# Kernel optimization log

Measured on AMD Instinct MI355X. Metric: run time of the kernel, lower is better.

Reference implementation:

```python
"""Hybrid bidirectional encoder trunk, two layers, applied with shared weights to two request batches.

Inputs: x_prompt (BATCH, SEQ, D_MODEL), x_sample (DEC_BATCH, DEC_SEQ, D_MODEL), plus per-layer weights.
Outputs: (y_prompt (BATCH, SEQ, D_MODEL), y_sample (DEC_BATCH, DEC_SEQ, D_MODEL)).
Even layers: one combined input projection split into bidirectional gated linear attention (GLA, chunked,
low-rank decay gates, 4 heads) and FNet Fourier mixing (4 channel groups), concatenated into one output projection.
Odd layers: grouped-query softmax attention with QK RMS-norm and 2-D axial rotary positions, 128-query blocks.
Every layer is followed by a SwiGLU FFN; all sub-layers are pre-RMSNorm residual.
"""
import jax, jax.numpy as jnp
from jax import lax
import numpy as np

D_MODEL = 1024
BATCH = 8
SEQ = 4096
DEPTH = 2
DEC_BATCH = 8
DEC_SEQ = 2048

GRID_W = 64
NORM_EPS = 1e-6
GLA_HEADS = 4
GLA_DK = 64
GLA_DV = 128
GLA_RANK = 16
GLA_GATE_NORM = 16.0
GLA_CHUNK = 64
FNET_GROUPS = 4
FNET_GW = 128
ATTN_HEADS = 8
KV_HEADS = 2
HEAD_DIM = 128
ROPE_THETA = 10000.0
Q_BLOCK = 128
FFN_HIDDEN = -(-8 * D_MODEL // (3 * 256)) * 256
AB_IN = 2 * GLA_HEADS * GLA_DK + 2 * GLA_HEADS * GLA_DV + 2 * GLA_RANK + FNET_GROUPS * FNET_GW
AB_OUT = GLA_HEADS * GLA_DV + FNET_GROUPS * FNET_GW
C_IN = (ATTN_HEADS + 2 * KV_HEADS) * HEAD_DIM


def rms_norm(x, gain):
    xf = x.astype(jnp.float32)
    y = xf * lax.rsqrt(jnp.mean(xf * xf, axis=-1, keepdims=True) + NORM_EPS)
    return (y * gain.astype(jnp.float32)).astype(x.dtype)


def gla_direction(q, k, v, g):
    b_, s_, h_, dk = q.shape
    dv = v.shape[-1]
    n = s_ // GLA_CHUNK
    qc = q.reshape(b_, n, GLA_CHUNK, h_, dk)
    kc = k.reshape(b_, n, GLA_CHUNK, h_, dk)
    vc = v.reshape(b_, n, GLA_CHUNK, h_, dv)
    gc = g.reshape(b_, n, GLA_CHUNK, h_, dk)
    bcum = jnp.cumsum(gc, axis=2)
    q_in = qc * jnp.exp(bcum)
    k_in = kc * jnp.exp(-bcum)
    lower = jnp.tril(jnp.ones((GLA_CHUNK, GLA_CHUNK), dtype=bool))
    att = jnp.where(lower, jnp.einsum('bnihd,bnjhd->bnhij', q_in, k_in), 0.0)
    o_intra = jnp.einsum('bnhij,bnjhe->bnihe', att, vc)
    b_last = bcum[:, :, -1]
    d_state = jnp.einsum('bnjhd,bnjhe->bnhde', kc * jnp.exp(b_last[:, :, None] - bcum), vc)

    def step(state, inp):
        ds, dec = inp
        return dec[..., None] * state + ds, state

    init = jnp.zeros((b_, h_, dk, dv), jnp.float32)
    _, s_prev = lax.scan(step, init, (jnp.moveaxis(d_state, 1, 0), jnp.moveaxis(jnp.exp(b_last), 1, 0)))
    s_prev = jnp.moveaxis(s_prev, 0, 1)
    o_inter = jnp.einsum('bnihd,bnhde->bnihe', q_in, s_prev)
    return (o_intra + o_inter).reshape(b_, s_, h_, dv)


def ab_mixer(x, norm_g, w_in, up_f, bias_f, up_b, bias_b, out_g, w_out):
    b_, s_, _ = x.shape
    f32 = jnp.float32
    h = rms_norm(x, norm_g)
    sizes = [GLA_HEADS * GLA_DK, GLA_HEADS * GLA_DK, GLA_HEADS * GLA_DV, GLA_HEADS * GLA_DV, GLA_RANK, GLA_RANK]
    cuts = [int(c) for c in np.cumsum(sizes)]
    q, k, v, r, lf, lb, f = jnp.split(h @ w_in, cuts, axis=-1)
    q = q.astype(f32).reshape(b_, s_, GLA_HEADS, GLA_DK) * (GLA_DK ** -0.5)
    k = k.astype(f32).reshape(b_, s_, GLA_HEADS, GLA_DK)
    v = v.astype(f32).reshape(b_, s_, GLA_HEADS, GLA_DV)
    g_f = (jax.nn.log_sigmoid(lf.astype(f32) @ up_f.astype(f32) + bias_f.astype(f32)) / GLA_GATE_NORM).reshape(b_, s_, GLA_HEADS, GLA_DK)
    g_b = (jax.nn.log_sigmoid(lb.astype(f32) @ up_b.astype(f32) + bias_b.astype(f32)) / GLA_GATE_NORM).reshape(b_, s_, GLA_HEADS, GLA_DK)
    o_f = gla_direction(q, k, v, g_f)
    o_b = jnp.flip(gla_direction(jnp.flip(q, 1), jnp.flip(k, 1), jnp.flip(v, 1), jnp.flip(g_b, 1)), 1)
    o = rms_norm(o_f + o_b, out_g).reshape(b_, s_, GLA_HEADS * GLA_DV) * jax.nn.silu(r.astype(f32))
    fg = f.astype(f32).reshape(b_, s_, FNET_GROUPS, FNET_GW)
    fo = jnp.real(jnp.fft.fft2(fg, axes=(1, 3), norm='ortho')).reshape(b_, s_, FNET_GROUPS * FNET_GW)
    mixed = jnp.concatenate([o, fo], axis=-1).astype(x.dtype) @ w_out
    return x + mixed


def axial_angles(s_):
    rows = s_ // GRID_W
    row_idx = jnp.repeat(jnp.arange(rows), GRID_W).astype(jnp.float32)
    col_idx = jnp.tile(jnp.arange(GRID_W), rows).astype(jnp.float32)
    half = HEAD_DIM // 2
    inv = ROPE_THETA ** (-jnp.arange(0, half, 2, dtype=jnp.float32) / half)
    return row_idx[:, None] * inv[None, :], col_idx[:, None] * inv[None, :]


def rope_rotate(x, ang):
    m = ang.shape[-1]
    x1, x2 = x[..., :m], x[..., m:]
    c = jnp.cos(ang)[:, None, :]
    s = jnp.sin(ang)[:, None, :]
    return jnp.concatenate([x1 * c - x2 * s, x2 * c + x1 * s], axis=-1)


def apply_axial_rope(x, ang_row, ang_col):
    half = HEAD_DIM // 2
    xf = x.astype(jnp.float32)
    out = jnp.concatenate([rope_rotate(xf[..., :half], ang_row), rope_rotate(xf[..., half:], ang_col)], axis=-1)
    return out.astype(x.dtype)


def c_mixer(x, norm_g, w_in, qn_g, kn_g, w_out):
    b_, s_, _ = x.shape
    h = rms_norm(x, norm_g)
    q, k, v = jnp.split(h @ w_in, [ATTN_HEADS * HEAD_DIM, (ATTN_HEADS + KV_HEADS) * HEAD_DIM], axis=-1)
    q = rms_norm(q.reshape(b_, s_, ATTN_HEADS, HEAD_DIM), qn_g)
    k = rms_norm(k.reshape(b_, s_, KV_HEADS, HEAD_DIM), kn_g)
    v = v.reshape(b_, s_, KV_HEADS, HEAD_DIM)
    ang_row, ang_col = axial_angles(s_)
    q = apply_axial_rope(q, ang_row, ang_col)
    k = apply_axial_rope(k, ang_row, ang_col)
    group = ATTN_HEADS // KV_HEADS
    nblk = s_ // Q_BLOCK
    qb = jnp.moveaxis(q.reshape(b_, nblk, Q_BLOCK, KV_HEADS, group, HEAD_DIM), 1, 0)
    scale = HEAD_DIM ** -0.5

    def block(qblk):
        sc = jnp.einsum('bqkgd,bskd->bkgqs', qblk, k).astype(jnp.float32) * scale
        pr = jax.nn.softmax(sc, axis=-1).astype(v.dtype)
        return jnp.einsum('bkgqs,bskd->bqkgd', pr, v)

    o = lax.map(block, qb)
    o = jnp.moveaxis(o, 0, 1).reshape(b_, s_, ATTN_HEADS * HEAD_DIM)
    return x + o @ w_out


def swiglu_ffn(x, norm_g, w_gate, w_up, w_down):
    h = rms_norm(x, norm_g)
    return x + (jax.nn.silu(h @ w_gate) * (h @ w_up)) @ w_down


def trunk(x, ab_norm, ab_w_in, gla_up_f, gla_bias_f, gla_up_b, gla_bias_b, gla_out_norm, ab_w_out,
          c_norm, c_w_in, c_q_norm, c_k_norm, c_w_out, ffn_norm, ffn_w_gate, ffn_w_up, ffn_w_down):
    for i in range(DEPTH):
        j = i // 2
        if i % 2 == 0:
            x = ab_mixer(x, ab_norm[j], ab_w_in[j], gla_up_f[j], gla_bias_f[j], gla_up_b[j], gla_bias_b[j],
                         gla_out_norm[j], ab_w_out[j])
        else:
            x = c_mixer(x, c_norm[j], c_w_in[j], c_q_norm[j], c_k_norm[j], c_w_out[j])
        x = swiglu_ffn(x, ffn_norm[i], ffn_w_gate[i], ffn_w_up[i], ffn_w_down[i])
    return x


def setup_inputs(seed: int = 0) -> dict:
    key = jax.random.key(seed)
    ks = jax.random.split(key, 24)
    ne = (DEPTH + 1) // 2
    no = DEPTH // 2
    f32 = jnp.float32

    def nrm(k, shape, scale):
        return jax.random.normal(k, shape, f32) * scale

    def gain(k, shape):
        return 1.0 + 0.01 * jax.random.normal(k, shape, f32)

    return {
        'x_prompt': nrm(ks[0], (BATCH, SEQ, D_MODEL), 1.0),
        'x_sample': nrm(ks[1], (DEC_BATCH, DEC_SEQ, D_MODEL), 1.0),
        'ab_norm': gain(ks[2], (ne, D_MODEL)),
        'ab_w_in': nrm(ks[3], (ne, D_MODEL, AB_IN), D_MODEL ** -0.5),
        'gla_up_f': nrm(ks[4], (ne, GLA_RANK, GLA_HEADS * GLA_DK), GLA_RANK ** -0.5),
        'gla_bias_f': nrm(ks[5], (ne, GLA_HEADS * GLA_DK), 0.1),
        'gla_up_b': nrm(ks[6], (ne, GLA_RANK, GLA_HEADS * GLA_DK), GLA_RANK ** -0.5),
        'gla_bias_b': nrm(ks[7], (ne, GLA_HEADS * GLA_DK), 0.1),
        'gla_out_norm': gain(ks[8], (ne, GLA_DV)),
        'ab_w_out': nrm(ks[9], (ne, AB_OUT, D_MODEL), AB_OUT ** -0.5),
        'c_norm': gain(ks[10], (no, D_MODEL)),
        'c_w_in': nrm(ks[11], (no, D_MODEL, C_IN), D_MODEL ** -0.5),
        'c_q_norm': gain(ks[12], (no, HEAD_DIM)),
        'c_k_norm': gain(ks[13], (no, HEAD_DIM)),
        'c_w_out': nrm(ks[14], (no, ATTN_HEADS * HEAD_DIM, D_MODEL), (ATTN_HEADS * HEAD_DIM) ** -0.5),
        'ffn_norm': gain(ks[15], (DEPTH, D_MODEL)),
        'ffn_w_gate': nrm(ks[16], (DEPTH, D_MODEL, FFN_HIDDEN), D_MODEL ** -0.5),
        'ffn_w_up': nrm(ks[17], (DEPTH, D_MODEL, FFN_HIDDEN), D_MODEL ** -0.5),
        'ffn_w_down': nrm(ks[18], (DEPTH, FFN_HIDDEN, D_MODEL), FFN_HIDDEN ** -0.5),
    }


def reference(x_prompt, x_sample, ab_norm, ab_w_in, gla_up_f, gla_bias_f, gla_up_b, gla_bias_b, gla_out_norm,
              ab_w_out, c_norm, c_w_in, c_q_norm, c_k_norm, c_w_out, ffn_norm, ffn_w_gate, ffn_w_up, ffn_w_down):
    y_prompt = trunk(x_prompt, ab_norm, ab_w_in, gla_up_f, gla_bias_f, gla_up_b, gla_bias_b, gla_out_norm, ab_w_out,
                     c_norm, c_w_in, c_q_norm, c_k_norm, c_w_out, ffn_norm, ffn_w_gate, ffn_w_up, ffn_w_down)
    y_sample = trunk(x_sample, ab_norm, ab_w_in, gla_up_f, gla_bias_f, gla_up_b, gla_bias_b, gla_out_norm, ab_w_out,
                     c_norm, c_w_in, c_q_norm, c_k_norm, c_w_out, ffn_norm, ffn_w_gate, ffn_w_up, ffn_w_down)
    return (y_prompt, y_sample)
```

## Files before the change

### kernel.hip

```cpp
#include <hip/hip_runtime.h>
#include <hip/hip_cooperative_groups.h>
#include <cstdio>
#include <cstdint>
namespace cg = cooperative_groups;
#define DEVI __device__ __forceinline__
namespace pg8 {
#define PG8_LAS __attribute__((address_space(3)))
typedef unsigned short bf16_t;
typedef short bf16x8 __attribute__((ext_vector_type(8)));
typedef float f32x4 __attribute__((ext_vector_type(4)));
typedef unsigned u32x4 __attribute__((ext_vector_type(4)));
constexpr int BM = 256, BK = 64, HALF = 128, HTB = HALF * BK * 2  , STAGE_BYTES = 8 * HTB, NXCD = 8, WGM = 8;

__host__ __device__ __forceinline__ int lds_byte(int r, int c) { const int st = (r >> 4) * 2 + (c >> 5), rr = r & 15, cc = c & 31, ob = rr * 64 + cc * 2; return st * 1024 + (ob ^ (((ob >> 9) & 1) << 5)); }
__host__ __device__ __forceinline__ void stage_rc(int b, int& R, int& C) { const int st = b / 1024, sb = b % 1024, swz = sb ^ (((sb >> 9) & 1) << 5); R = (st >> 1) * 16 + swz / 64; C = (st & 1) * 32 + (swz % 64) / 2; }
__host__ __device__ __forceinline__ int perm32(int rho) { const int n = rho >> 4, i = rho & 15; return 8 * (i >> 2) + 4 * n + (i & 3); }

struct Unit { int pm, pn; };
struct Gemm { const bf16_t* A; const bf16_t* Bt; int M, N, K; };

struct StaticOrder {
    int nM, nN, nwg, G, c;
    __host__ __device__ void init(int M, int N, int G_, int c_) { nM = M / BM; nN = N / BM; nwg = nM * nN; G = G_; c = c_; }
    __host__ __device__ bool next(int i, Unit& u) const {
        const long L = (long)i * G + c; if (L >= nwg) return false;
        int wgid = (int)L; { const int q = nwg / NXCD, r = nwg % NXCD, xcd = wgid % NXCD, off = wgid / NXCD; wgid = (xcd < r ? xcd * (q + 1) : r * (q + 1) + (xcd - r) * q) + off; }
        const int nig = WGM * nN, gid = wgid / nig, fm = gid * WGM, gsz = (nM - fm) < WGM ? (nM - fm) : WGM;
        u.pm = fm + ((wgid % nig) % gsz); u.pn = (wgid % nig) / gsz; return true;
    }
    __device__ __forceinline__ void a_ready(const Unit&) const {}
    __device__ __forceinline__ void done(const Unit&) const {}
};

__device__ __forceinline__ unsigned cvt_pk_bf16(float lo, float hi) { unsigned r; asm volatile("v_cvt_pk_bf16_f32 %0, %1, %2" : "=v"(r) : "v"(lo), "v"(hi)); return r; }
template <class Epi, class Sched, bool ALIGN_EPI = false, bool SP2 = false>
__device__ __forceinline__ void gemm_phase(PG8_LAS unsigned char* lds, const Gemm g, const Sched& S, const Epi& E) {
    int tid_ = threadIdx.x; asm volatile("" : "+v"(tid_));
    const int tid = tid_, wid = __builtin_amdgcn_readfirstlane(tid >> 6), lane = tid & 63, wr = wid >> 2, wc = wid & 3, fr = lane & 15, fq = lane >> 4;
    const int K = g.K, nt = K / BK;
    unsigned voffA[2], voffB[2];
#pragma unroll
    for (int i = 0; i < 2; ++i) { int R, C; stage_rc(tid * 16 + i * 8192, R, C); const int Rb = Epi::PERM ? ((R & ~31) + perm32(R & 31)) : R;
        voffA[i] = (unsigned)(R * K + C) * 2u; voffB[i] = (unsigned)(Rb * K + C) * 2u; }
    const size_t kstep = (size_t)(BK * 2);
    const size_t hstep = (size_t)HALF * K * 2;
    const size_t tstep = 2 * hstep;
    const unsigned ldsw = (unsigned)wid * 1024u;
    const int aoff = lds_byte(wr * 64 + fr, fq * 8), boff = lds_byte(wc * 32 + fr, fq * 8);
#define PG8_SA(b, h) (((b) * 2 + (h)) * HTB)
#define PG8_SB(b, h) ((4 + (b) * 2 + (h)) * HTB)
#define PG8_STAGE(bufoff, gbase, voff) do { _Pragma("unroll") for (int _i = 0; _i < 2; ++_i) \
        __builtin_amdgcn_global_load_lds((const unsigned*)((const char*)(gbase) + (voff)[_i]), (PG8_LAS unsigned*)(lds + (bufoff) + ldsw + _i * 8192), 16, 0, 0); } while (0)
#define PG8_LDA(dst, b, h) do { _Pragma("unroll") for (int m = 0; m < 4; ++m) _Pragma("unroll") for (int k = 0; k < 2; ++k) dst[m][k] = *(const PG8_LAS bf16x8*)(lds + PG8_SA(b, h) + aoff + m * 2048 + k * 1024); } while (0)
#define PG8_LDB(dst, b, h) do { _Pragma("unroll") for (int n = 0; n < 2; ++n) _Pragma("unroll") for (int k = 0; k < 2; ++k) dst[n][k] = *(const PG8_LAS bf16x8*)(lds + PG8_SB(b, h) + boff + n * 2048 + k * 1024); } while (0)
#define PG8_MMA(ai, bj, At, Bt) do { __builtin_amdgcn_s_setprio(1); _Pragma("unroll") for (int m = 0; m < 4; ++m) _Pragma("unroll") for (int n = 0; n < 2; ++n) _Pragma("unroll") for (int k = 0; k < 2; ++k) \
        acc[ai][bj][m][n] = __builtin_amdgcn_mfma_f32_16x16x32_bf16(Bt[n][k], At[m][k], acc[ai][bj][m][n], 0, 0, 0); __builtin_amdgcn_s_setprio(0); } while (0)
#define PG8_WAIT_V(n) asm volatile("s_waitcnt vmcnt(" #n ")" ::: "memory")
#define PG8_WAIT_L(n) asm volatile("s_waitcnt lgkmcnt(" #n ")" ::: "memory")
#define PG8_BAR __builtin_amdgcn_s_barrier()
#define PG8_SCHED __builtin_amdgcn_sched_barrier(0)
    Unit cur, nxt; int ui = 0;
    if (!S.next(0, cur)) return;
    f32x4 acc[2][2][4][2];
#pragma unroll
    for (int a = 0; a < 2; ++a)
#pragma unroll
        for (int b = 0; b < 2; ++b)
#pragma unroll
            for (int m = 0; m < 4; ++m)
#pragma unroll
                for (int n = 0; n < 2; ++n) acc[a][b][m][n] = (f32x4){0.f, 0.f, 0.f, 0.f};
    bf16x8 At[4][2], B0[2][2], B1[2][2];
    const char* cA = (const char*)g.A + (size_t)cur.pm * tstep; const char* cB = (const char*)g.Bt + (size_t)cur.pn * tstep;
    S.a_ready(cur);
    if constexpr (SP2) {
        PG8_STAGE(PG8_SB(0, 0), cB, voffB); PG8_STAGE(PG8_SB(0, 1), cB + hstep, voffB); PG8_STAGE(PG8_SA(0, 0), cA, voffA); PG8_STAGE(PG8_SA(0, 1), cA + hstep, voffA);
        if (wr == 1) PG8_BAR;
        PG8_WAIT_V(2); PG8_BAR;
        PG8_STAGE(PG8_SB(1, 0), cB + kstep, voffB); PG8_STAGE(PG8_SA(1, 0), cA + kstep, voffA); PG8_STAGE(PG8_SB(1, 1), cB + hstep + kstep, voffB);
        PG8_WAIT_V(6); PG8_BAR;
    } else {
        PG8_STAGE(PG8_SB(0, 0), cB, voffB); PG8_STAGE(PG8_SA(0, 0), cA, voffA); PG8_STAGE(PG8_SB(0, 1), cB + hstep, voffB); PG8_STAGE(PG8_SA(0, 1), cA + hstep, voffA);
        if (wr == 1) PG8_BAR;
        PG8_WAIT_V(4); PG8_BAR;
        PG8_STAGE(PG8_SB(1, 0), cB + kstep, voffB); PG8_STAGE(PG8_SA(1, 0), cA + kstep, voffA); PG8_STAGE(PG8_SB(1, 1), cB + hstep + kstep, voffB);
        PG8_WAIT_V(6); PG8_BAR;
    }
    for (;;) {
        const bool has_next = S.next(ui + 1, nxt);
        const char* nA = has_next ? (const char*)g.A + (size_t)nxt.pm * tstep : cA; const char* nB = has_next ? (const char*)g.Bt + (size_t)nxt.pn * tstep : cB;
        for (int t = 0; t < nt; t += 2) {
            const bool last = (t == nt - 2);
            const char* a1 = cA + (size_t)(t + 1) * kstep;
            const char* a2 = last ? nA : cA + (size_t)(t + 2) * kstep; const char* b2 = last ? nB : cB + (size_t)(t + 2) * kstep;
            const char* a3 = a2 + kstep; const char* b3 = b2 + kstep;
            if (last && has_next) S.a_ready(nxt);
            if constexpr (SP2) {
            PG8_LDB(B0, 0, 0); PG8_LDB(B1, 0, 1); PG8_SCHED; PG8_LDA(At, 0, 0); PG8_STAGE(PG8_SA(1, 1), a1 + hstep, voffA);
            PG8_WAIT_V(8); PG8_WAIT_L(0); PG8_BAR; PG8_MMA(0, 0, At, B0); PG8_MMA(0, 1, At, B1); PG8_BAR; PG8_SCHED;
            PG8_LDA(At, 0, 1); PG8_STAGE(PG8_SB(0, 0), b2, voffB); PG8_STAGE(PG8_SB(0, 1), b2 + hstep, voffB); PG8_STAGE(PG8_SA(0, 0), a2, voffA);
            PG8_WAIT_V(8); PG8_WAIT_L(0); PG8_BAR; PG8_MMA(1, 0, At, B0); PG8_MMA(1, 1, At, B1); PG8_BAR; PG8_SCHED;
            PG8_LDB(B0, 1, 0); PG8_LDB(B1, 1, 1); PG8_SCHED; PG8_LDA(At, 1, 0); PG8_STAGE(PG8_SA(0, 1), a2 + hstep, voffA);
            PG8_WAIT_V(8); PG8_WAIT_L(0); PG8_BAR; PG8_MMA(0, 0, At, B0); PG8_MMA(0, 1, At, B1); PG8_BAR; PG8_SCHED;
            PG8_LDA(At, 1, 1); PG8_STAGE(PG8_SB(1, 0), b3, voffB); PG8_STAGE(PG8_SB(1, 1), b3 + hstep, voffB); PG8_STAGE(PG8_SA(1, 0), a3, voffA);
            PG8_WAIT_V(8); PG8_WAIT_L(0); PG8_BAR; PG8_MMA(1, 0, At, B0); PG8_MMA(1, 1, At, B1); PG8_BAR; PG8_SCHED;
            } else {
            PG8_LDB(B0, 0, 0); PG8_SCHED; PG8_LDA(At, 0, 0); PG8_STAGE(PG8_SA(1, 1), a1 + hstep, voffA);
            PG8_WAIT_L(8); PG8_BAR; PG8_WAIT_L(0); PG8_MMA(0, 0, At, B0); PG8_BAR; PG8_SCHED;
            PG8_LDB(B1, 0, 1); PG8_STAGE(PG8_SB(0, 0), b2, voffB);
            PG8_BAR; PG8_WAIT_L(0); PG8_MMA(0, 1, At, B1); PG8_BAR;
            PG8_LDA(At, 0, 1); PG8_STAGE(PG8_SA(0, 0), a2, voffA);
            PG8_BAR; PG8_WAIT_L(0); PG8_MMA(1, 0, At, B0); PG8_BAR; PG8_SCHED;
            PG8_STAGE(PG8_SB(0, 1), b2 + hstep, voffB);
            PG8_WAIT_V(6); PG8_BAR; PG8_MMA(1, 1, At, B1); PG8_BAR;
            PG8_LDB(B0, 1, 0); PG8_SCHED; PG8_LDA(At, 1, 0); PG8_STAGE(PG8_SA(0, 1), a2 + hstep, voffA);
            PG8_WAIT_L(8); PG8_BAR; PG8_WAIT_L(0); PG8_MMA(0, 0, At, B0); PG8_BAR; PG8_SCHED;
            PG8_LDB(B1, 1, 1); PG8_STAGE(PG8_SB(1, 0), b3, voffB);
            PG8_BAR; PG8_WAIT_L(0); PG8_MMA(0, 1, At, B1); PG8_BAR;
            PG8_LDA(At, 1, 1); PG8_STAGE(PG8_SA(1, 0), a3, voffA);
            PG8_BAR; PG8_WAIT_L(0); PG8_MMA(1, 0, At, B0); PG8_BAR; PG8_SCHED;
            PG8_STAGE(PG8_SB(1, 1), b3 + hstep, voffB);
            PG8_WAIT_V(6); PG8_BAR; PG8_MMA(1, 1, At, B1); PG8_BAR;
            }
        }
        if constexpr (ALIGN_EPI) { if (wr == 0) PG8_BAR; }
        if constexpr (!Epi::AFTER_DRAIN) { E(acc, cur, wr, wc, fr, fq); S.done(cur); }
        if (!has_next) break;
#pragma unroll
        for (int a = 0; a < 2; ++a)
#pragma unroll
            for (int b = 0; b < 2; ++b)
#pragma unroll
                for (int m = 0; m < 4; ++m)
#pragma unroll
                    for (int n = 0; n < 2; ++n) acc[a][b][m][n] = (f32x4){0.f, 0.f, 0.f, 0.f};
        cur = nxt; cA = nA; cB = nB; ++ui;
        if constexpr (ALIGN_EPI) { if (wr == 1) PG8_BAR; }
    }
    PG8_WAIT_V(0);
    if constexpr (!ALIGN_EPI) { if (wr == 0) PG8_BAR; }
    PG8_BAR;
    if constexpr (Epi::AFTER_DRAIN) { E.fused(acc, cur, wr, wc, fr, fq, lds, wid, lane); S.done(cur); }
#undef PG8_SA
#undef PG8_SB
#undef PG8_STAGE
#undef PG8_LDA
#undef PG8_LDB
#undef PG8_MMA
#undef PG8_WAIT_V
#undef PG8_WAIT_L
#undef PG8_BAR
#undef PG8_SCHED
}
}

typedef unsigned short bf16_t;
typedef short bf16x8 __attribute__((ext_vector_type(8)));
typedef float f32x4 __attribute__((ext_vector_type(4)));
typedef float f32x16 __attribute__((ext_vector_type(16)));
typedef unsigned u32x4 __attribute__((ext_vector_type(4)));
typedef unsigned u32x2 __attribute__((ext_vector_type(2)));
typedef float f32x2_t __attribute__((ext_vector_type(2)));
typedef __bf16 bf16x2_t __attribute__((ext_vector_type(2)));

constexpr int TP = 32768, TS = 16384, TT = TP + TS, DM = 1024, FFH = 2816, SP = 4096, SS = 2048;
constexpr float EPS = 1e-6f;
constexpr size_t MiB = 1u << 20;
constexpr size_t WS_CTL = 0, CTL_BYTES = 64 * 1024;
constexpr size_t WS_ROPE = 1 * MiB;
constexpr size_t WS_W_AB1 = 2 * MiB;
constexpr size_t WS_W_FT = 6 * MiB;
constexpr size_t WS_W_ABO = 8 * MiB;
constexpr size_t WS_W_GU0 = 10 * MiB;
constexpr size_t WS_W_D0 = 21 * MiB;
constexpr size_t WS_W_QKV = 27 * MiB;
constexpr size_t WS_W_CO = 30 * MiB;
constexpr size_t WS_W_GU1 = 32 * MiB;
constexpr size_t WS_W_D1 = 43 * MiB;
constexpr size_t WS_DEC = 49 * MiB;
constexpr size_t WS_C4 = 51 * MiB, WS_S4 = 67 * MiB;
constexpr size_t WS_C2 = 83 * MiB, WS_S2 = 87 * MiB;
constexpr size_t WS_PCP = 91 * MiB, WS_PSP = 107 * MiB;
constexpr size_t WS_PCS = 123 * MiB, WS_PSS = 131 * MiB;
constexpr size_t WS_SSQ = 1 * MiB + 256 * 1024;
constexpr size_t WS_XBA = 51 * MiB;
constexpr size_t WS_XBB = 147 * MiB;
constexpr size_t WS_H = WS_XBB;
constexpr size_t WS_BIG = 243 * MiB;
constexpr size_t WS_QKVR = WS_BIG;
constexpr size_t WS_G = WS_BIG + 144 * MiB;
constexpr size_t WS_FOLDF = WS_BIG;
constexpr size_t WS_FOLDG = WS_BIG + 4 * MiB;
constexpr size_t WS_ACT = WS_BIG;
constexpr size_t WS_Q = WS_BIG, WS_K = WS_BIG + 96 * MiB, WS_V = WS_BIG + 120 * MiB, WS_AO = WS_BIG + 144 * MiB;
constexpr size_t WS_END = WS_BIG + 264 * MiB;
constexpr size_t OUT_YTPC = 0, OUT_YTPS = 32 * MiB, OUT_YTSC = 64 * MiB, OUT_YTSS = 80 * MiB, OUT_DST = 96 * MiB;

DEVI float bf2f(bf16_t x) { return __uint_as_float(((unsigned)x) << 16); }
DEVI unsigned pk2(float lo, float hi) { f32x2_t v = {lo, hi}; bf16x2_t b = __builtin_convertvector(v, bf16x2_t); return __builtin_bit_cast(unsigned, b); }
DEVI bf16_t f2bf(float f) { return (bf16_t)(pk2(f, 0.f) & 0xffffu); }
DEVI u32x4 pk8(f32x4 a, f32x4 b) { u32x4 w; w.x = pk2(a[0], a[1]); w.y = pk2(a[2], a[3]); w.z = pk2(b[0], b[1]); w.w = pk2(b[2], b[3]); return w; }
DEVI float wave_sum(float v) {
#pragma unroll
    for (int o = 1; o < 64; o <<= 1) v += __shfl_xor(v, o);
    return v;
}
DEVI float logsig(float z) { return fminf(z, 0.f) - log1pf(__expf(-fabsf(z))); }
DEVI float silu(float z) { return z / (1.f + __expf(-z)); }

enum { EM_AB1, EM_AB1T, EM_FNETP, EM_FNETS, EM_RESIN, EM_RES, EM_GLU, EM_QKV };
template <int MODE, bool NEXT = false> struct Epi {
    static constexpr bool PERM = true, AFTER_DRAIN = false;
    bf16_t* O0; bf16_t* O1; bf16_t* O2; float* F0; const float* X0; const float* X1; const float* B0; const float* B1;
    const float* SQI; float* SQO; bf16_t* XBN; const float* GN;
    DEVI float rstd_of(int row) const { return rsqrtf(SQI[row] * (1.f / 1024.f) + EPS); }
    DEVI void operator()(const f32x4 (&acc)[2][2][4][2], const pg8::Unit& u, int wr, int wc, int fr, int fq) const {
        const int rbase = u.pm * 256 + wr * 64 + fr, cb = wc * 32 + 8 * fq;
        f32x4 ga[2][2];
        if constexpr (NEXT) {
#pragma unroll
            for (int bj = 0; bj < 2; ++bj) { ga[bj][0] = *(const f32x4*)(GN + u.pn * 256 + bj * 128 + cb); ga[bj][1] = *(const f32x4*)(GN + u.pn * 256 + bj * 128 + cb + 4); } }
        if constexpr (MODE == EM_AB1T) {
#pragma unroll
            for (int bj = 0; bj < 2; ++bj) { const f32x4 s0 = *(const f32x4*)(SQI + u.pn * 256 + bj * 128 + cb), s1 = *(const f32x4*)(SQI + u.pn * 256 + bj * 128 + cb + 4);
#pragma unroll
                for (int j = 0; j < 4; ++j) { ga[bj][0][j] = rsqrtf(s0[j] * (1.f / 1024.f) + EPS); ga[bj][1][j] = rsqrtf(s1[j] * (1.f / 1024.f) + EPS); } } }
        float rsv[2][4];
        if constexpr (MODE == EM_AB1 || MODE == EM_GLU || MODE == EM_QKV) {
#pragma unroll
            for (int ai = 0; ai < 2; ++ai)
#pragma unroll
                for (int m = 0; m < 4; ++m) rsv[ai][m] = SQI[rbase + ai * 128 + m * 16];
#pragma unroll
            for (int ai = 0; ai < 2; ++ai)
#pragma unroll
                for (int m = 0; m < 4; ++m) rsv[ai][m] = rsqrtf(rsv[ai][m] * (1.f / 1024.f) + EPS);
        }
#pragma unroll
        for (int ai = 0; ai < 2; ++ai)
#pragma unroll
            for (int m = 0; m < 4; ++m) {
                const int row = rbase + ai * 128 + m * 16;
                float rs = 1.f, ssq = 0.f;
                if constexpr (MODE == EM_AB1 || MODE == EM_GLU || MODE == EM_QKV) rs = rsv[ai][m];
                if constexpr (MODE == EM_GLU) {
                    const f32x4 g0 = acc[ai][0][m][0] * rs, g1 = acc[ai][0][m][1] * rs, u0 = acc[ai][1][m][0] * rs, u1 = acc[ai][1][m][1] * rs;
                    f32x4 a, b;
#pragma unroll
                    for (int j = 0; j < 4; ++j) { a[j] = silu(g0[j]) * u0[j]; b[j] = silu(g1[j]) * u1[j]; }
                    *(u32x4*)(O0 + (size_t)row * FFH + u.pn * 128 + cb) = pk8(a, b);
                } else {
#pragma unroll
                    for (int bj = 0; bj < 2; ++bj) {
                        f32x4 v0 = acc[ai][bj][m][0] * rs, v1 = acc[ai][bj][m][1] * rs;
                        const int c = bj * 128 + cb;
                        if constexpr (MODE == EM_AB1T) { v0 = v0 * ga[bj][0]; v1 = v1 * ga[bj][1]; }
                        if constexpr (MODE == EM_AB1) {
                            if (u.pn < 6) { *(u32x4*)(O0 + (size_t)row * 1536 + u.pn * 256 + c) = pk8(v0, v1); }
                            else { const int dir = u.pn - 6; const float* bias = dir ? B1 : B0;
                                const f32x4 b0 = *(const f32x4*)(bias + c), b1 = *(const f32x4*)(bias + c + 4);
                                f32x4 a, b;
#pragma unroll
                                for (int j = 0; j < 4; ++j) { a[j] = logsig(v0[j] + b0[j]) * 0.0625f; b[j] = logsig(v1[j] + b1[j]) * 0.0625f; }
                                float* gp = F0 + (size_t)row * 512 + dir * 256 + c; *(f32x4*)gp = a; *(f32x4*)(gp + 4) = b; }
                        } else if constexpr (MODE == EM_AB1T) {
                            const int cc = row, t0 = u.pn * 256;
                            bf16_t* dst;
                            if (t0 < TP) { const int b = t0 >> 12, s = (t0 & 4095) + c; dst = O0 + (size_t)(cc >> 9) * (4096 * 4096) + (size_t)(b * 512 + (cc & 511)) * 4096 + s; }
                            else { const int tt = t0 - TP, b = tt >> 11, s = (tt & 2047) + c; dst = O1 + (size_t)(cc >> 9) * (4096 * 2048) + (size_t)(b * 512 + (cc & 511)) * 2048 + s; }
                            *(u32x4*)dst = pk8(v0, v1);
                        } else if constexpr (MODE == EM_FNETP) {
                            *(u32x4*)(O0 + ((size_t)(u.pn >> 1) * 2048 + row) * 512 + (u.pn & 1) * 256 + c) = pk8(v0, v1);
                        } else if constexpr (MODE == EM_FNETS) {
                            *(u32x4*)(O0 + ((size_t)(u.pn >> 1) * 1024 + row) * 512 + (u.pn & 1) * 256 + c) = pk8(v0, v1);
                        } else if constexpr (MODE == EM_RESIN) {
                            const float* xp = (row < TP ? X0 + (size_t)row * 1024 : X1 + (size_t)(row - TP) * 1024) + u.pn * 256 + c;
                            float* op = F0 + (size_t)row * 1024 + u.pn * 256 + c;
                            const f32x4 x0 = *(const f32x4*)xp + v0, x1 = *(const f32x4*)(xp + 4) + v1;
                            *(f32x4*)op = x0; *(f32x4*)(op + 4) = x1;
                            if constexpr (NEXT) { ssq += (x0[0] * x0[0] + x0[1] * x0[1]) + (x0[2] * x0[2] + x0[3] * x0[3]) + (x1[0] * x1[0] + x1[1] * x1[1]) + (x1[2] * x1[2] + x1[3] * x1[3]);
                                *(u32x4*)(XBN + (size_t)row * 1024 + u.pn * 256 + c) = pk8(x0 * ga[bj][0], x1 * ga[bj][1]); }
                        } else if constexpr (MODE == EM_RES) {
                            float* op = F0 + (size_t)row * 1024 + u.pn * 256 + c;
                            const f32x4 x0 = *(const f32x4*)op + v0, x1 = *(const f32x4*)(op + 4) + v1;
                            *(f32x4*)op = x0; *(f32x4*)(op + 4) = x1;
                            if constexpr (NEXT) { ssq += (x0[0] * x0[0] + x0[1] * x0[1]) + (x0[2] * x0[2] + x0[3] * x0[3]) + (x1[0] * x1[0] + x1[1] * x1[1]) + (x1[2] * x1[2] + x1[3] * x1[3]);
                                *(u32x4*)(XBN + (size_t)row * 1024 + u.pn * 256 + c) = pk8(x0 * ga[bj][0], x1 * ga[bj][1]); }
                        } else if constexpr (MODE == EM_QKV) {
                            bf16_t* dst;
                            if (u.pn < 4) dst = O0 + (size_t)row * 1024 + u.pn * 256 + c;
                            else if (u.pn == 4) dst = O1 + (size_t)row * 256 + c;
                            else dst = O2 + (size_t)row * 256 + c;
                            *(u32x4*)dst = pk8(v0, v1);
                        }
                    }
                    if constexpr (NEXT) { ssq += __shfl_xor(ssq, 16); ssq += __shfl_xor(ssq, 32); if (fq == 0) atomicAdd(SQO + row, ssq); }
                }
            }
    }
};

DEVI void p_fold(const float* win, const float* upf, const float* upb, float* FF, float* FG, float* tab, int gw, int NGW, int lane) {
    if (threadIdx.x < 128) tab[threadIdx.x] = cospif((float)threadIdx.x * (1.f / 64.f));
    __syncthreads();
    for (int it = gw; it < 1024 * 16; it += NGW) {
        const int k = it >> 4, cb = it & 15, cc = cb * 64 + lane, part = cc >> 9, g = (cc >> 7) & 3, l = cc & 127;
        const float* wr = win + (size_t)k * 2080 + 1568 + g * 128;
        const int sh = part ? 96 : 0;
        float acc = 0.f;
#pragma unroll 8
        for (int w = 0; w < 128; ++w) acc += wr[w] * tab[(w * l + sh) & 127];
        FF[(size_t)k * 1024 + cc] = acc;
    }
    for (int it = gw; it < 1024 * 8; it += NGW) {
        const int k = it >> 3, nb = it & 7, n = nb * 64 + lane, dir = n >> 8, nn = n & 255;
        const float* wr = win + (size_t)k * 2080 + 1536 + dir * 16;
        const float* up = dir ? upb : upf;
        float acc = 0.f;
#pragma unroll
        for (int r = 0; r < 16; ++r) acc += wr[r] * up[r * 256 + nn];
        FG[(size_t)k * 512 + n] = acc;
    }
    __syncthreads();
}
DEVI void p_dft(bf16_t* C, bf16_t* Sn, int S, int logS, int gt, int NGT) {
    const int lri = logS - 3;
    const long total = (long)(S / 2) << lri;
    const float nrm = rsqrtf((float)S * 128.f), xs = 2.f / (float)S;
    for (long it = gt; it < 2 * total; it += NGT) {
        const int part = it >= total; const long i2 = part ? it - total : it;
        const int k = (int)(i2 >> lri), s0 = (int)(i2 & ((1 << lri) - 1)) * 8;
        float v[8];
#pragma unroll
        for (int j = 0; j < 8; ++j) { const int idx = (k * (s0 + j)) & (S - 1); const float x = (float)idx * xs; v[j] = (part ? sinpif(x) : cospif(x)) * nrm; }
        u32x4 w; w.x = pk2(v[0], v[1]); w.y = pk2(v[2], v[3]); w.z = pk2(v[4], v[5]); w.w = pk2(v[6], v[7]);
        *(u32x4*)((part ? Sn : C) + (size_t)k * S + s0) = w;
    }
}
DEVI void p_fcombine(const bf16_t* PC, const bf16_t* PS, bf16_t* MIX, int tokbase, int S, int logSH, int gt, int NGT) {
    const int total = 8 << (logSH + 6);
    for (int it = gt; it < total; it += NGT) {
        const int ch = it & 63, k = (it >> 6) & ((1 << logSH) - 1), b = it >> (6 + logSH);
        const u32x4 pc = *(const u32x4*)(PC + ((size_t)(b << logSH) + k) * 512 + ch * 8), ps = *(const u32x4*)(PS + ((size_t)(b << logSH) + k) * 512 + ch * 8);
        u32x4 lo, hi;
#pragma unroll
        for (int j = 0; j < 4; ++j) { const float c0 = __uint_as_float(pc[j] << 16), c1 = __uint_as_float(pc[j] & 0xffff0000u), s0 = __uint_as_float(ps[j] << 16), s1 = __uint_as_float(ps[j] & 0xffff0000u);
            lo[j] = pk2(c0 - s0, c1 - s1); hi[j] = pk2(c0 + s0, c1 + s1); }
        *(u32x4*)(MIX + (size_t)(tokbase + b * S + k) * 1024 + 512 + ch * 8) = lo;
        if (k) *(u32x4*)(MIX + (size_t)(tokbase + b * S + S - k) * 1024 + 512 + ch * 8) = hi;
    }
}
DEVI void p_fmid(const bf16_t* YC, bf16_t* MIX, int tokbase, int S, int gw, int NGW, int lane) {
    const float nrm = rsqrtf((float)S * 128.f);
    for (int r = gw; r < 4096; r += NGW) {
        const bf16_t* row = YC + (size_t)r * S; float acc = 0.f;
        for (int s0 = lane * 8; s0 < S; s0 += 512) { const u32x4 w = *(const u32x4*)(row + s0);
#pragma unroll
            for (int j = 0; j < 4; ++j) acc += __uint_as_float(w[j] << 16) - __uint_as_float(w[j] & 0xffff0000u); }
        acc = wave_sum(acc);
        if (lane == 0) MIX[(size_t)(tokbase + (r >> 9) * S + S / 2) * 1024 + 512 + (r & 511)] = f2bf(acc * nrm);
    }
}
DEVI void p_norm(const float* src0, const float* src1, const float* gain, bf16_t* H, float* SQ, int gw, int NGW, int lane) {
    f32x4 gv[4];
#pragma unroll
    for (int j = 0; j < 4; ++j) gv[j] = *((const f32x4*)gain + lane + 64 * j);
    for (int m = gw; m < TT; m += NGW) {
        const f32x4* xr = (const f32x4*)(m < TP ? src0 + (size_t)m * DM : src1 + (size_t)(m - TP) * DM) + lane;
        f32x4 v[4]; float s = 0.f;
#pragma unroll
        for (int j = 0; j < 4; ++j) { v[j] = xr[64 * j]; s += (v[j].x * v[j].x + v[j].y * v[j].y) + (v[j].z * v[j].z + v[j].w * v[j].w); }
        const float rstd = 1.f; { const float tot = wave_sum(s); if (lane == 0) SQ[m] = tot; }
        u32x2* o8 = (u32x2*)(H + (size_t)m * DM) + lane;
#pragma unroll
        for (int j = 0; j < 4; ++j) { u32x2 w; w.x = pk2(v[j].x * rstd * gv[j].x, v[j].y * rstd * gv[j].y); w.y = pk2(v[j].z * rstd * gv[j].z, v[j].w * rstd * gv[j].w); o8[64 * j] = w; }
    }
}
DEVI void tr_item(const float* W, int ld, int col0, bf16_t* WT, int Kd, int drow0, float scale, float* scr, int k0, int n0, int lane) {
#pragma unroll 8
    for (int i = 0; i < 32; ++i) { const int kk = 2 * i + (lane >> 5); scr[kk * 33 + (lane & 31)] = W[(size_t)(k0 + kk) * ld + col0 + n0 + (lane & 31)]; }
    asm volatile("s_waitcnt lgkmcnt(0)" ::: "memory");
    const int c = lane & 7;
#pragma unroll
    for (int j = 0; j < 4; ++j) { const int n = (lane >> 3) + 8 * j; const float* s = scr + (8 * c) * 33 + n;
        u32x4 o; o.x = pk2(s[0] * scale, s[33] * scale); o.y = pk2(s[66] * scale, s[99] * scale); o.z = pk2(s[132] * scale, s[165] * scale); o.w = pk2(s[198] * scale, s[231] * scale);
        *(u32x4*)(WT + (size_t)(drow0 + n) * Kd + k0 + 8 * c) = o; }
    asm volatile("s_waitcnt lgkmcnt(0)" ::: "memory");
}
template <int MAP> DEVI bool tr_mat(int& r, const float* W, int ld, int col0, int K, int ncols, bf16_t* WT, int drow, float scale, float* scr, int lane) {
    const int nblk = ncols >> 5, cnt = (K >> 6) * nblk;
    if (r >= cnt) { r -= cnt; return false; }
    const int kb = r / nblk, nb = r - kb * nblk, n0 = nb * 32;
    int d0 = drow + n0;
    if (MAP == 1) d0 = (n0 >> 7) * 256 + (n0 & 127);
    if (MAP == 2) d0 = (n0 >> 7) * 256 + 128 + (n0 & 127);
    tr_item(W, ld, col0, WT, K, d0, scale, scr, kb * 64, n0, lane);
    return true;
}

constexpr int GP = 144;
constexpr int L_QF = 0, L_QB = 9216, L_KF = 18432, L_KB = 27648, L_VT = 36864, L_ATF = 55296, L_ATB = 64512, L_SPF = 73728, L_SPB = 92160, L_SEG = 110592;
constexpr int L_KDF = 0, L_KDB = 9216;
DEVI int crow(int r, int hi) { return (r & 3) + 8 * (r >> 2) + 4 * hi; }
DEVI bf16x8 ldf(const unsigned char* base, int row, int ks, int hi) { return *(const bf16x8*)(base + row * GP + ks * 32 + hi * 16); }

DEVI void gla_prefix(const float* G, int tok0, int h, float* SEG, int tid, float (&bF)[8], float (&bB)[8], float& totF, float& totB) {
    const int d = tid & 63, sg = tid >> 6;
    float gf[8], gb[8];
#pragma unroll
    for (int i = 0; i < 8; ++i) { const float* p = G + (size_t)(tok0 + 8 * sg + i) * 512 + h * 64 + d; gf[i] = p[0]; gb[i] = p[256]; }
    bF[0] = gf[0];
#pragma unroll
    for (int i = 1; i < 8; ++i) bF[i] = bF[i - 1] + gf[i];
    bB[7] = gb[7];
#pragma unroll
    for (int i = 6; i >= 0; --i) bB[i] = bB[i + 1] + gb[i];
    SEG[sg * 64 + d] = bF[7]; SEG[512 + sg * 64 + d] = bB[0];
    __syncthreads();
    float offF = 0.f, offB = 0.f; totF = 0.f; totB = 0.f;
#pragma unroll
    for (int s = 0; s < 8; ++s) { const float a = SEG[s * 64 + d], b = SEG[512 + s * 64 + d]; totF += a; totB += b; if (s < sg) offF += a; if (s > sg) offB += b; }
#pragma unroll
    for (int i = 0; i < 8; ++i) { bF[i] += offF; bB[i] += offB; }
}
DEVI void gla_stage_vt(const bf16_t* QKVR, int tok0, int h, unsigned char* VT, int tid) {
    const int e = tid & 127, s4 = tid >> 7;
    unsigned w[8];
#pragma unroll
    for (int i = 0; i < 8; ++i) {
        const unsigned lo = QKVR[(size_t)(tok0 + 16 * s4 + 2 * i) * 1536 + 512 + h * 128 + e], hi = QKVR[(size_t)(tok0 + 16 * s4 + 2 * i + 1) * 1536 + 512 + h * 128 + e];
        w[i] = lo | (hi << 16); }
    u32x4 a = {w[0], w[1], w[2], w[3]}, b = {w[4], w[5], w[6], w[7]};
    *(u32x4*)(VT + e * GP + s4 * 32) = a; *(u32x4*)(VT + e * GP + s4 * 32 + 16) = b;
}
DEVI void gla_a_item(int item, const bf16_t* QKVR, const float* G, bf16_t* DST, float* DEC, unsigned char* lds, int tid, int wave, int lane) {
    const int n = item >> 2, h = item & 3, tok0 = n * 64, d = tid & 63, sg = tid >> 6;
    float bF[8], bB[8], totF, totB;
    gla_prefix(G, tok0, h, (float*)(lds + L_SEG), tid, bF, bB, totF, totB);
    float kf[8], kb[8];
#pragma unroll
    for (int i = 0; i < 8; ++i) { const float kk = bf2f(QKVR[(size_t)(tok0 + 8 * sg + i) * 1536 + 256 + h * 64 + d]); kf[i] = kk * __expf(totF - bF[i]); kb[i] = kk * __expf(totB - bB[i]); }
    { u32x4 a = {pk2(kf[0], kf[1]), pk2(kf[2], kf[3]), pk2(kf[4], kf[5]), pk2(kf[6], kf[7])}, b = {pk2(kb[0], kb[1]), pk2(kb[2], kb[3]), pk2(kb[4], kb[5]), pk2(kb[6], kb[7])};
      *(u32x4*)(lds + L_KDF + d * GP + sg * 16) = a; *(u32x4*)(lds + L_KDB + d * GP + sg * 16) = b; }
    if (sg == 0) { DEC[(size_t)(item * 2) * 64 + d] = __expf(totF); DEC[(size_t)(item * 2 + 1) * 64 + d] = __expf(totB); }
    gla_stage_vt(QKVR, tok0, h, lds + L_VT, tid);
    __syncthreads();
    { const int dir = wave >> 2, et = wave & 3, r32 = lane & 31, hi = lane >> 5;
      const unsigned char* KD = lds + (dir ? L_KDB : L_KDF);
      f32x16 c0 = {}, c1 = {};
#pragma unroll
      for (int ks = 0; ks < 4; ++ks) { const bf16x8 b = ldf(lds + L_VT, 32 * et + r32, ks, hi), a0 = ldf(KD, r32, ks, hi), a1 = ldf(KD, 32 + r32, ks, hi);
          c0 = __builtin_amdgcn_mfma_f32_32x32x16_bf16(a0, b, c0, 0, 0, 0); c1 = __builtin_amdgcn_mfma_f32_32x32x16_bf16(a1, b, c1, 0, 0, 0); }
      bf16_t* dst = DST + (size_t)(item * 2 + dir) * 8192 + (32 * et + r32) * 64 + 4 * hi;
#pragma unroll
      for (int q = 0; q < 4; ++q) { u32x2 w0 = {pk2(c0[4 * q], c0[4 * q + 1]), pk2(c0[4 * q + 2], c0[4 * q + 3])}, w1 = {pk2(c1[4 * q], c1[4 * q + 1]), pk2(c1[4 * q + 2], c1[4 * q + 3])};
          *(u32x2*)(dst + 8 * q) = w0; *(u32x2*)(dst + 32 + 8 * q) = w1; } }
    __syncthreads();
}
DEVI void p_scan(bf16_t* DST, const float* DEC, int gt) {
    const int combo = gt >> 10, el = gt & 1023, e = el >> 3, d0 = (el & 7) * 8;
    const int seq = combo >> 3, h = (combo >> 1) & 3, dir = combo & 1;
    const int nch = seq < 8 ? 64 : 32, n0 = seq < 8 ? seq * 64 : 512 + (seq - 8) * 32;
    float S[8];
#pragma unroll
    for (int j = 0; j < 8; ++j) S[j] = 0.f;
    for (int st0 = 0; st0 < nch; st0 += 4) {
        u32x4 ds[4]; f32x4 dc0[4], dc1[4];
#pragma unroll
        for (int u = 0; u < 4; ++u) { const int n = dir ? nch - 1 - (st0 + u) : st0 + u; const size_t item = (size_t)((n0 + n) * 4 + h) * 2 + dir;
            ds[u] = *(const u32x4*)(DST + item * 8192 + e * 64 + d0); dc0[u] = *(const f32x4*)(DEC + item * 64 + d0); dc1[u] = *(const f32x4*)(DEC + item * 64 + d0 + 4); }
#pragma unroll
        for (int u = 0; u < 4; ++u) { const int n = dir ? nch - 1 - (st0 + u) : st0 + u; const size_t item = (size_t)((n0 + n) * 4 + h) * 2 + dir;
            u32x4 w = {pk2(S[0], S[1]), pk2(S[2], S[3]), pk2(S[4], S[5]), pk2(S[6], S[7])};
            *(u32x4*)(DST + item * 8192 + e * 64 + d0) = w;
            S[0] = dc0[u][0] * S[0] + __uint_as_float(ds[u][0] << 16); S[1] = dc0[u][1] * S[1] + __uint_as_float(ds[u][0] & 0xffff0000u);
            S[2] = dc0[u][2] * S[2] + __uint_as_float(ds[u][1] << 16); S[3] = dc0[u][3] * S[3] + __uint_as_float(ds[u][1] & 0xffff0000u);
            S[4] = dc1[u][0] * S[4] + __uint_as_float(ds[u][2] << 16); S[5] = dc1[u][1] * S[5] + __uint_as_float(ds[u][2] & 0xffff0000u);
            S[6] = dc1[u][2] * S[6] + __uint_as_float(ds[u][3] << 16); S[7] = dc1[u][3] * S[7] + __uint_as_float(ds[u][3] & 0xffff0000u); }
    }
}
DEVI void gla_c_item(int item, const bf16_t* QKVR, const float* G, const bf16_t* DST, const float* outg, bf16_t* MIX, unsigned char* lds, int tid, int wave, int lane) {
    const int n = item >> 2, h = item & 3, tok0 = n * 64, d = tid & 63, sg = tid >> 6, r32 = lane & 31, hi = lane >> 5;
    float bF[8], bB[8], totF, totB;
    gla_prefix(G, tok0, h, (float*)(lds + L_SEG), tid, bF, bB, totF, totB);
    bf16_t* QF = (bf16_t*)(lds + L_QF); bf16_t* QB = (bf16_t*)(lds + L_QB); bf16_t* KF = (bf16_t*)(lds + L_KF); bf16_t* KB = (bf16_t*)(lds + L_KB);
#pragma unroll
    for (int i = 0; i < 8; ++i) { const bf16_t* tr = QKVR + (size_t)(tok0 + 8 * sg + i) * 1536 + h * 64 + d; const float qv = bf2f(tr[0]), kv = bf2f(tr[256]);
        const int o = (8 * sg + i) * (GP / 2) + d;
        QF[o] = f2bf(qv * __expf(bF[i])); KF[o] = f2bf(kv * __expf(-bF[i])); QB[o] = f2bf(qv * __expf(bB[i])); KB[o] = f2bf(kv * __expf(-bB[i])); }
    gla_stage_vt(QKVR, tok0, h, lds + L_VT, tid);
#pragma unroll
    for (int p = 0; p < 2; ++p) { const int row = (tid >> 3) + 64 * p, c = tid & 7;
        *(u32x4*)(lds + L_SPF + row * GP + c * 16) = *(const u32x4*)(DST + (size_t)(item * 2) * 8192 + row * 64 + c * 8);
        *(u32x4*)(lds + L_SPB + row * GP + c * 16) = *(const u32x4*)(DST + (size_t)(item * 2 + 1) * 8192 + row * 64 + c * 8); }
    __syncthreads();
    { const int dir = wave >> 2, it = (wave >> 1) & 1, jt = wave & 1;
      const unsigned char* Qd = lds + (dir ? L_QB : L_QF); const unsigned char* Kd = lds + (dir ? L_KB : L_KF);
      f32x16 c = {};
#pragma unroll
      for (int ks = 0; ks < 4; ++ks) c = __builtin_amdgcn_mfma_f32_32x32x16_bf16(ldf(Qd, 32 * it + r32, ks, hi), ldf(Kd, 32 * jt + r32, ks, hi), c, 0, 0, 0);
      bf16_t* AT = (bf16_t*)(lds + (dir ? L_ATB : L_ATF));
      const int j = 32 * jt + r32;
#pragma unroll
      for (int r = 0; r < 16; ++r) { const int i = 32 * it + crow(r, hi); const bool keep = dir ? (j >= i) : (j <= i); AT[i * (GP / 2) + j] = f2bf(keep ? c[r] : 0.f); } }
    __syncthreads();
    { const int it = wave >> 2, et = wave & 3;
      f32x16 o = {};
#pragma unroll
      for (int dir = 0; dir < 2; ++dir) {
          const unsigned char* AT = lds + (dir ? L_ATB : L_ATF); const unsigned char* Qd = lds + (dir ? L_QB : L_QF); const unsigned char* SPd = lds + (dir ? L_SPB : L_SPF);
#pragma unroll
          for (int ks = 0; ks < 4; ++ks) o = __builtin_amdgcn_mfma_f32_32x32x16_bf16(ldf(AT, 32 * it + r32, ks, hi), ldf(lds + L_VT, 32 * et + r32, ks, hi), o, 0, 0, 0);
#pragma unroll
          for (int ks = 0; ks < 4; ++ks) o = __builtin_amdgcn_mfma_f32_32x32x16_bf16(ldf(Qd, 32 * it + r32, ks, hi), ldf(SPd, 32 * et + r32, ks, hi), o, 0, 0, 0); }
      __syncthreads();
      float* OB = (float*)lds;
#pragma unroll
      for (int r = 0; r < 16; ++r) OB[(32 * it + crow(r, hi)) * 132 + 32 * et + r32] = o[r]; }
    __syncthreads();
    { const int i = tid >> 3, s8 = tid & 7; const float* OB = (const float*)lds + i * 132 + 16 * s8;
      f32x4 v[4]; float ss = 0.f;
#pragma unroll
      for (int q = 0; q < 4; ++q) { v[q] = *(const f32x4*)(OB + 4 * q); ss += (v[q].x * v[q].x + v[q].y * v[q].y) + (v[q].z * v[q].z + v[q].w * v[q].w); }
      ss += __shfl_xor(ss, 1); ss += __shfl_xor(ss, 2); ss += __shfl_xor(ss, 4);
      const float rstd = rsqrtf(ss * (1.f / 128.f) + EPS);
      const int tok = tok0 + i;
      const u32x4 r0 = *(const u32x4*)(QKVR + (size_t)tok * 1536 + 1024 + h * 128 + 16 * s8), r1 = *(const u32x4*)(QKVR + (size_t)tok * 1536 + 1024 + h * 128 + 16 * s8 + 8);
      float y[16];
#pragma unroll
      for (int q = 0; q < 4; ++q) { const f32x4 g = *(const f32x4*)(outg + 16 * s8 + 4 * q);
          const unsigned w0 = q < 2 ? r0[2 * q] : r1[2 * (q - 2)], w1 = q < 2 ? r0[2 * q + 1] : r1[2 * (q - 2) + 1];
          y[4 * q + 0] = v[q].x * rstd * g.x * silu(__uint_as_float(w0 << 16)); y[4 * q + 1] = v[q].y * rstd * g.y * silu(__uint_as_float(w0 & 0xffff0000u));
          y[4 * q + 2] = v[q].z * rstd * g.z * silu(__uint_as_float(w1 << 16)); y[4 * q + 3] = v[q].w * rstd * g.w * silu(__uint_as_float(w1 & 0xffff0000u)); }
      u32x4 a = {pk2(y[0], y[1]), pk2(y[2], y[3]), pk2(y[4], y[5]), pk2(y[6], y[7])}, b = {pk2(y[8], y[9]), pk2(y[10], y[11]), pk2(y[12], y[13]), pk2(y[14], y[15])};
      bf16_t* mp = MIX + (size_t)tok * 1024 + h * 128 + 16 * s8;
      *(u32x4*)mp = a; *(u32x4*)(mp + 8) = b; }
    __syncthreads();
}

DEVI void p_qkrope(bf16_t* Q, bf16_t* K, const float* qg, const float* kg, const float2* rope, int gw, int NGW, int lane) {
    const int i = lane & 31, hh = lane >> 5;
    float gq[4], gk[4];
#pragma unroll
    for (int j = 0; j < 4; ++j) { gq[j] = qg[32 * j + i]; gk[j] = kg[32 * j + i]; }
    for (int t = gw; t < TT; t += NGW) {
        const int s = t < TP ? (t & 4095) : ((t - TP) & 2047);
        const float2 rr = rope[(s >> 6) * 32 + i], rc = rope[(s & 63) * 32 + i];
#pragma unroll
        for (int p = 0; p < 5; ++p) {
            const int slot = 2 * p + hh;
            bf16_t* base = slot < 8 ? Q + (size_t)t * 1024 + slot * 128 : K + (size_t)t * 256 + (slot - 8) * 128;
            float x[4]; float ss = 0.f;
#pragma unroll
            for (int j = 0; j < 4; ++j) { x[j] = bf2f(base[32 * j + i]); ss += x[j] * x[j]; }
            ss += __shfl_xor(ss, 1); ss += __shfl_xor(ss, 2); ss += __shfl_xor(ss, 4); ss += __shfl_xor(ss, 8); ss += __shfl_xor(ss, 16);
            const float rstd = rsqrtf(ss * (1.f / 128.f) + EPS);
#pragma unroll
            for (int j = 0; j < 4; ++j) x[j] *= rstd * (slot < 8 ? gq[j] : gk[j]);
            base[i] = f2bf(x[0] * rr.x - x[1] * rr.y); base[32 + i] = f2bf(x[1] * rr.x + x[0] * rr.y);
            base[64 + i] = f2bf(x[2] * rc.x - x[3] * rc.y); base[96 + i] = f2bf(x[3] * rc.x + x[2] * rc.y);
        }
    }
}
namespace attn {
using bf16 = unsigned short;
constexpr int   D = 128, NW = 8, QBLK = 32, KVBLK = 64;
constexpr float SCALE = 0.088388347648318440f;
constexpr float THR = 8.f;
constexpr int SDEPTH = 2;
constexpr int LDQ = 1024, LDK = 256, LDO = 1024;
constexpr size_t SHM_V = KVBLK * D * 2, SHM_K = KVBLK * D * 2, SHM_ATTN = 2 * SHM_V + 2 * SHM_K + NW * 64 * 4;
using bf16x8 = __attribute__((ext_vector_type(8))) short;
using s16x4  = __attribute__((ext_vector_type(4))) short;
using f32x16 = __attribute__((ext_vector_type(16))) float;
using f32x8  = __attribute__((ext_vector_type(8))) float;
using u32x4  = __attribute__((ext_vector_type(4))) unsigned;
#define KSWZ(row, colB) ((row) * 256 + ((colB) ^ (((row) & 7) << 4)))
#define SBAR() __builtin_amdgcn_sched_barrier(0)
__device__ __forceinline__ int crow(int r, int hi) { return (r & 3) + 8 * (r >> 2) + 4 * hi; }
__device__ __forceinline__ unsigned cvtpk(float lo, float hi) {
  unsigned r; asm volatile("v_cvt_pk_bf16_f32 %0, %1, %2" : "=v"(r) : "v"(lo), "v"(hi)); return r;
}
template <typename TIn> struct Stage;
template <> struct Stage<bf16>  { using T = bf16x8;
  __device__ static __forceinline__ T ld8(const bf16* p) { return *reinterpret_cast<const bf16x8*>(p); }
  __device__ static __forceinline__ bf16x8 tobf(T x) { return x; } };
template <> struct Stage<float> { using T = f32x8;
  __device__ static __forceinline__ T ld8(const float* p) { return *reinterpret_cast<const f32x8*>(p); }
  __device__ static __forceinline__ bf16x8 tobf(T x) {
    u32x4 w = {cvtpk(x[0], x[1]), cvtpk(x[2], x[3]), cvtpk(x[4], x[5]), cvtpk(x[6], x[7])}; return *reinterpret_cast<bf16x8*>(&w); } };

__device__ __forceinline__ void partialSM(f32x16& p0, f32x16& p1, float& m_reg, float& mn, float& alpha) {
  constexpr float C = SCALE * 1.4426950408889634f;
  float pmax = p0[0]; for (int r = 1; r < 16; ++r) pmax = fmaxf(pmax, p0[r]); for (int r = 0; r < 16; ++r) pmax = fmaxf(pmax, p1[r]);
  { auto rr = __builtin_amdgcn_permlane32_swap(__float_as_uint(pmax), __float_as_uint(pmax), false, false);
    pmax = fmaxf(__uint_as_float(rr[0]), __uint_as_float(rr[1])); }
  if (__builtin_expect(__all(pmax - m_reg <= THR / SCALE), 1)) { mn = m_reg; alpha = 1.f; }
  else { mn = fmaxf(m_reg, pmax); alpha = __builtin_amdgcn_exp2f((m_reg - mn) * C); m_reg = mn; }
  float mnC = -mn * C;
  for (int r = 0; r < 16; ++r) p0[r] = fmaf(p0[r], C, mnC); for (int r = 0; r < 16; ++r) p1[r] = fmaf(p1[r], C, mnC);
  for (int r = 0; r < 16; ++r) p0[r] = __builtin_amdgcn_exp2f(p0[r]);
}
__device__ __forceinline__ void finishSM(f32x16& p0, f32x16& p1, float alpha, float& l_reg, bf16x8& pa0, bf16x8& pa1, bf16x8& pa2, bf16x8& pa3) {
  for (int r = 0; r < 16; ++r) p1[r] = __builtin_amdgcn_exp2f(p1[r]);
  float ps = 0; for (int r = 0; r < 16; ++r) ps += p0[r]; for (int r = 0; r < 16; ++r) ps += p1[r];
  { auto rr = __builtin_amdgcn_permlane32_swap(__float_as_uint(ps), __float_as_uint(ps), false, false);
    ps = __uint_as_float(rr[0]) + __uint_as_float(rr[1]); }
  l_reg = l_reg * alpha + ps;
#define PK4(P, BASE, OUT) do { unsigned a0 = cvtpk(P[BASE + 0], P[BASE + 1]), a1 = cvtpk(P[BASE + 2], P[BASE + 3]);   \
    unsigned b0 = cvtpk(P[BASE + 4], P[BASE + 5]), b1 = cvtpk(P[BASE + 6], P[BASE + 7]);                              \
    auto r0 = __builtin_amdgcn_permlane32_swap(a0, b0, false, false); auto r1 = __builtin_amdgcn_permlane32_swap(a1, b1, false, false); \
    u32x4 w = {r0[0], r1[0], r0[1], r1[1]}; OUT = *reinterpret_cast<bf16x8*>(&w); } while (0)
  PK4(p0, 0, pa0); PK4(p0, 8, pa1); PK4(p1, 0, pa2); PK4(p1, 8, pa3);
#undef PK4
}
__device__ __forceinline__ void qkt(f32x16& p0, f32x16& p1, const bf16* Ks, const bf16x8* qr, int r32, int hi) {
  p0 = f32x16{}; p1 = f32x16{};
  for (int d0 = 0; d0 < 8; ++d0) { int cb = (d0 * 16 + hi * 8) * 2;
    bf16x8 b0 = *reinterpret_cast<const bf16x8*>((const char*)Ks + KSWZ(r32, cb));
    bf16x8 b1 = *reinterpret_cast<const bf16x8*>((const char*)Ks + KSWZ(32 + r32, cb));
    p0 = __builtin_amdgcn_mfma_f32_32x32x16_bf16(b0, qr[d0], p0, 0, 0, 0);
    p1 = __builtin_amdgcn_mfma_f32_32x32x16_bf16(b1, qr[d0], p1, 0, 0, 0); }
}
__device__ __forceinline__ int v_st(int k, int c) { const int kk = (k & ~0xC) | ((k & 4) << 1) | ((k & 8) >> 1); return ((kk >> 3) * 4 + (c >> 5)) * 512 + ((kk & 7) * 32 + (c & 31)) * 2; }
__device__ __forceinline__ int v_rd_base(int lane) { return ((lane & 3) << 3) | (((lane >> 2) & 3) << 6) | (((lane >> 4) & 1) << 5) | (((lane >> 5) & 1) << 8); }
constexpr int v_rd_off(int d0, int ks, int half) { return d0 * 512 + ks * 4096 + half * 2048; }
template <int OFF> __device__ __forceinline__ s16x4 tr_read(int vb) {
  s16x4 r; asm volatile("ds_read_b64_tr_b16 %0, %1 offset:%2" : "=&v"(r) : "v"(vb), "i"(OFF) : "memory"); return r;
}
template <int D0> __device__ __forceinline__ void pv_one(f32x16& od, int vb, bf16x8 pa0, bf16x8 pa1, bf16x8 pa2, bf16x8 pa3) {
  const s16x4 l0 = tr_read<v_rd_off(D0, 0, 0)>(vb), h0 = tr_read<v_rd_off(D0, 0, 1)>(vb), l1 = tr_read<v_rd_off(D0, 1, 0)>(vb), h1 = tr_read<v_rd_off(D0, 1, 1)>(vb);
  const s16x4 l2 = tr_read<v_rd_off(D0, 2, 0)>(vb), h2 = tr_read<v_rd_off(D0, 2, 1)>(vb), l3 = tr_read<v_rd_off(D0, 3, 0)>(vb), h3 = tr_read<v_rd_off(D0, 3, 1)>(vb);
  asm volatile("s_waitcnt lgkmcnt(0)" ::: "memory"); SBAR();
#define PK(L, H) (bf16x8){L[0], L[1], L[2], L[3], H[0], H[1], H[2], H[3]}
  od = __builtin_amdgcn_mfma_f32_32x32x16_bf16(pa0, PK(l0, h0), od, 0, 0, 0);
  od = __builtin_amdgcn_mfma_f32_32x32x16_bf16(pa1, PK(l1, h1), od, 0, 0, 0);
  od = __builtin_amdgcn_mfma_f32_32x32x16_bf16(pa2, PK(l2, h2), od, 0, 0, 0);
  od = __builtin_amdgcn_mfma_f32_32x32x16_bf16(pa3, PK(l3, h3), od, 0, 0, 0);
#undef PK
}
__device__ __forceinline__ void pv_d0(f32x16* o, int vb, bf16x8 pa0, bf16x8 pa1, bf16x8 pa2, bf16x8 pa3) {
  pv_one<0>(o[0], vb, pa0, pa1, pa2, pa3); pv_one<1>(o[1], vb, pa0, pa1, pa2, pa3); pv_one<2>(o[2], vb, pa0, pa1, pa2, pa3); pv_one<3>(o[3], vb, pa0, pa1, pa2, pa3);
}

template <typename TQ>
__device__ __forceinline__ void attn_dense_body(const TQ* __restrict__ Qb, const bf16* __restrict__ Kh, const bf16* __restrict__ Vh,
                                                bf16* __restrict__ Ob, int seq, char* lds) {
  using St = Stage<bf16>; using SQ = Stage<TQ>;
  const int tid = threadIdx.x, wid = __builtin_amdgcn_readfirstlane(tid >> 6), lane = tid & 63, r32 = lane & 31, hi = lane >> 5;
  bf16* V_lds = (bf16*)lds; bf16* K_lds = (bf16*)(lds + 2 * SHM_V);
  float* ws = (float*)(lds + 2 * SHM_V + 2 * SHM_K) + wid * 64; float* li_l = ws; float* al_l = ws + 32;
  float m_reg = -1e30f, l_reg = 0; f32x16 o[4] = {}; bf16x8 qr[8];
  const TQ* Qw = Qb + (long)(wid * QBLK + r32) * LDQ + hi * 8;
#pragma unroll
  for (int d0 = 0; d0 < 8; ++d0) qr[d0] = SQ::tobf(SQ::ld8(Qw + d0 * 16));
  const int sr = tid >> 4, sc = (tid & 15) * 8, vst0 = v_st(sr, sc), vst1 = v_st(32 + sr, sc);
  const int vb0 = (int)(uintptr_t)V_lds + v_rd_base(lane);
  struct { typename St::T vs0, vs1, ks0, ks1; } sr_[SDEPTH];
#define SLOAD(i, k0) do { sr_[i].vs0 = St::ld8(&Vh[(long)((k0) + sr) * LDK + sc]); sr_[i].vs1 = St::ld8(&Vh[(long)((k0) + 32 + sr) * LDK + sc]); \
    sr_[i].ks0 = St::ld8(&Kh[(long)((k0) + sr) * LDK + sc]); sr_[i].ks1 = St::ld8(&Kh[(long)((k0) + 32 + sr) * LDK + sc]); } while (0)
#define SWRITE(b, i) do { *(bf16x8*)((char*)V_lds + (b) * SHM_V + vst0) = St::tobf(sr_[i].vs0);          \
    *(bf16x8*)((char*)V_lds + (b) * SHM_V + vst1) = St::tobf(sr_[i].vs1); int kc = sc * 2;               \
    *(bf16x8*)((char*)K_lds + (b) * SHM_K + KSWZ(sr, kc)) = St::tobf(sr_[i].ks0);                       \
    *(bf16x8*)((char*)K_lds + (b) * SHM_K + KSWZ(32 + sr, kc)) = St::tobf(sr_[i].ks1); } while (0)
#define SWAIT() do { if constexpr (SDEPTH == 2) asm volatile("s_waitcnt vmcnt(4)" ::: "memory"); else asm volatile("s_waitcnt vmcnt(0)" ::: "memory"); } while (0)
#define RESC(a) do { if (__any((a) < 1.f)) { if (hi == 0) al_l[r32] = (a); asm volatile("s_waitcnt lgkmcnt(0)" ::: "memory"); \
    for (int d = 0; d < 4; ++d) for (int r = 0; r < 16; ++r) o[d][r] *= al_l[crow(r, hi)]; } } while (0)
  f32x16 pA0, pA1, pB0, pB1; float mnA, mnB, alA, alB; bf16x8 pa0, pa1, pa2, pa3; const int NT = seq / KVBLK;
  constexpr int SE = 0, SO = SDEPTH - 1;
  SLOAD(SE, 0); asm volatile("s_waitcnt vmcnt(0)" ::: "memory"); SWRITE(0, SE); __syncthreads();
  qkt(pA0, pA1, K_lds, qr, r32, hi); partialSM(pA0, pA1, m_reg, mnA, alA);
  SLOAD(SO, KVBLK); if constexpr (SDEPTH == 2) { if (2 < NT) SLOAD(SE, 2 * KVBLK); }
  SWAIT(); SWRITE(1, SO); __syncthreads();
  for (int j = 1; j + 1 < NT; j += 2) {
    SBAR(); qkt(pB0, pB1, (bf16*)((char*)K_lds + SHM_K), qr, r32, hi);
    finishSM(pA0, pA1, alA, l_reg, pa0, pa1, pa2, pa3); SBAR();
    SLOAD(SO, (j + SDEPTH) * KVBLK); SBAR();
    pv_d0(o, vb0, pa0, pa1, pa2, pa3); partialSM(pB0, pB1, m_reg, mnB, alB);
    __syncthreads(); SWAIT(); SWRITE(0, SE);
    RESC(alB); __syncthreads();
    SBAR(); qkt(pA0, pA1, K_lds, qr, r32, hi);
    finishSM(pB0, pB1, alB, l_reg, pa0, pa1, pa2, pa3); SBAR();
    if (SDEPTH == 1 || j + 3 < NT) SLOAD(SE, (j + 1 + SDEPTH) * KVBLK); SBAR();
    pv_d0(o, vb0 + (int)SHM_V, pa0, pa1, pa2, pa3); partialSM(pA0, pA1, m_reg, mnA, alA);
    __syncthreads(); SWAIT(); SWRITE(1, SO);
    RESC(alA); __syncthreads();
  }
  SBAR(); qkt(pB0, pB1, (bf16*)((char*)K_lds + SHM_K), qr, r32, hi);
  finishSM(pA0, pA1, alA, l_reg, pa0, pa1, pa2, pa3); SBAR();
  pv_d0(o, vb0, pa0, pa1, pa2, pa3); partialSM(pB0, pB1, m_reg, mnB, alB);
  __syncthreads(); RESC(alB);
  finishSM(pB0, pB1, alB, l_reg, pa0, pa1, pa2, pa3); SBAR();
  pv_d0(o, vb0 + (int)SHM_V, pa0, pa1, pa2, pa3);
  if (hi == 0) li_l[r32] = l_reg; asm volatile("s_waitcnt lgkmcnt(0)" ::: "memory");
  float rli[16];
#pragma unroll
  for (int r = 0; r < 16; ++r) rli[r] = __builtin_amdgcn_rcpf(li_l[crow(r, hi)]);
  bf16* Ow = Ob + (long)(wid * QBLK) * LDO;
#pragma unroll
  for (int r = 0; r < 16; ++r) { int orow = crow(r, hi);
    for (int d0 = 0; d0 < 4; ++d0) Ow[(long)orow * LDO + d0 * 32 + r32] = (bf16)(cvtpk(o[d0][r] * rli[r], 0.f) & 0xffffu); }
#undef SLOAD
#undef SWRITE
#undef SWAIT
#undef RESC
}

#undef KSWZ
#undef SBAR
}

constexpr int LDS_BYTES = 135168;
struct Args { const float* in[19]; float* out; unsigned char* ws; };
#define LAS3 __attribute__((address_space(3)))

#define RLX_AGENT __ATOMIC_RELAXED, __HIP_MEMORY_SCOPE_AGENT
#define XB_TMO      128
#define XB_XCNT(j)  (256  + 64 * (j))
#define XB_XSUB(j)  (1280 + 64 * (j))
#define XB_XGEN(j)  (2304 + 64 * (j))
#define XB_TOP      3328
#define XB_TOPGEN   3392
#define XCD_BAR_WORDS 3456
#define XB_SPIN_CAP (1u << 18)

__device__ __forceinline__ unsigned xb_ld(unsigned* p)              { return __hip_atomic_load(p, __ATOMIC_RELAXED, __HIP_MEMORY_SCOPE_AGENT); }
__device__ __forceinline__ unsigned xb_add(unsigned* p, unsigned v) { return __hip_atomic_fetch_add(p, v, __ATOMIC_RELAXED, __HIP_MEMORY_SCOPE_AGENT); }
__device__ __forceinline__ unsigned xb_xcc_id() { return (unsigned)__builtin_amdgcn_s_getreg((3 << 11) | 20) & 0xFu; }
#define XB_SPIN(cond, bar) do { unsigned _sp = 0; while (cond) { __builtin_amdgcn_s_sleep(1); \
    if ((++_sp & 255u) == 0u) { if (xb_ld(&(bar)[XB_TMO])) break; if (_sp > XB_SPIN_CAP) { atomicAdd(&(bar)[XB_TMO], 1u); break; } } } } while (0)

struct XcdBarrier {
    unsigned* bar; unsigned x;
    volatile LAS3 unsigned* st;
};

__device__ __forceinline__ XcdBarrier xcd_barrier_post(unsigned* bar, volatile LAS3 unsigned* st) {
    XcdBarrier b; b.bar = bar; b.x = xb_xcc_id(); b.st = st;
    if (threadIdx.x == 0) (void)xb_add(&bar[XB_XCNT(b.x)], 1u);
    return b;
}
__device__ __forceinline__ void xcd_barrier_complete(unsigned* bar, unsigned x, unsigned& nloc, unsigned& nx) {
    const unsigned G = gridDim.x * gridDim.y * gridDim.z;
    unsigned sum, cnt, mine, sp = 0u;
    for (;;) {
        sum = 0u; cnt = 0u; mine = 0u;
#pragma unroll
        for (unsigned j = 0; j < 16; ++j) { const unsigned c = xb_ld(&bar[XB_XCNT(j)]); sum += c; cnt += (c > 0u) ? 1u : 0u; mine = (j == x) ? c : mine; }
        if (sum == G) break;
        __builtin_amdgcn_s_sleep(1);
        if ((++sp & 255u) == 0u) { if (xb_ld(&bar[XB_TMO])) break; if (sp > XB_SPIN_CAP) { atomicAdd(&bar[XB_TMO], 1u); break; } }
    }
    nloc = mine > 0u ? mine : 1u; nx = cnt > 0u ? cnt : 1u;
}

__device__ __forceinline__ void xcd_barrier(const XcdBarrier& b) {
    asm volatile("s_waitcnt vmcnt(0)" ::: "memory");
    __syncthreads();
    if (threadIdx.x == 0) {
        unsigned* bar = b.bar;
        __builtin_amdgcn_s_waitcnt(0);
        unsigned nloc = b.st[0], nx = b.st[1];
        if (nloc == 0u) { xcd_barrier_complete(bar, b.x, nloc, nx); b.st[0] = nloc; b.st[1] = nx; }
        const unsigned old = xb_add(&bar[XB_XSUB(b.x)], 1u);
        const unsigned gen = old / nloc;
        if (old + 1u == (gen + 1u) * nloc) {
            __builtin_amdgcn_fence(__ATOMIC_RELEASE, "agent");
            asm volatile("s_waitcnt vmcnt(0)" ::: "memory");
            const unsigned og = xb_add(&bar[XB_TOP], 1u);
            const unsigned tg = og / nx;
            if (og + 1u == (tg + 1u) * nx) xb_add(&bar[XB_TOPGEN], 1u);
            else XB_SPIN(xb_ld(&bar[XB_TOPGEN]) == tg, bar);
            __builtin_amdgcn_fence(__ATOMIC_ACQUIRE, "agent");
            xb_add(&bar[XB_XGEN(b.x)], 1u);
            asm volatile("s_waitcnt vmcnt(0)" ::: "memory");
        } else {
            XB_SPIN(xb_ld(&bar[XB_XGEN(b.x)]) == gen, bar);
            __builtin_amdgcn_fence(__ATOMIC_ACQUIRE, "agent");
            asm volatile("s_waitcnt vmcnt(0)" ::: "memory");
        }
    }
    __syncthreads();
}

constexpr int MISC_OFF = 131072;
constexpr int CW_BAR = 4096;
typedef const __attribute__((address_space(4))) Args* CArgsP;
#ifndef PHM
#define PHM 0xFFFFFFu
#endif
#ifndef PROBE_GLU
#define PROBE_GLU 0
#endif
#ifndef PROBE_ATTN
#define PROBE_ATTN 0
#endif
#define PH(b) ((PHM >> (b)) & 1u)
#define PHASE_VARS \
    CArgsP ap = (CArgsP)__builtin_amdgcn_kernarg_segment_ptr(); asm volatile("" : "+s"(ap)); \
    int tid = threadIdx.x; asm volatile("" : "+v"(tid)); \
    const int lane = tid & 63, wave = __builtin_amdgcn_readfirstlane(tid >> 6); \
    const int G = gridDim.x, bx = blockIdx.x, gw = bx * 8 + wave, NGW = G * 8, gt = bx * 512 + tid, NGT = G * 512; \
    unsigned char* ws = ap->ws; float* out = ap->out; bf16_t* H = (bf16_t*)(ws + WS_H); \
    (void)lane; (void)gw; (void)NGW; (void)gt; (void)NGT; (void)out; (void)H; (void)bx; (void)G;
#define GRID_SYNC_CG() cg::this_grid().sync()
#define GRID_SYNC() do { CArgsP ap_ = (CArgsP)__builtin_amdgcn_kernarg_segment_ptr(); asm volatile("" : "+s"(ap_)); \
    XcdBarrier b_; b_.bar = (unsigned*)(ap_->ws + WS_CTL) + CW_BAR; b_.x = xb_xcc_id(); b_.st = (volatile LAS3 unsigned*)(lds3 + MISC_OFF); xcd_barrier(b_); } while (0)

#define SSQP(k) ((float*)(ws + WS_SSQ) + (size_t)(k) * TT)
template <int LAYER> DEVI void ffn_block(LAS3 unsigned char* lds3) {
    { PHASE_VARS
      for (int rep_ = 0; rep_ < (PROBE_GLU ? 2 : 1); ++rep_) if (PH(18)) { pg8::Gemm g{(const bf16_t*)(ws + WS_XBA), (const bf16_t*)(ws + (LAYER ? WS_W_GU1 : WS_W_GU0)), TT, 2 * FFH, 1024}; pg8::StaticOrder S; S.init(TT, 2 * FFH, G, bx);
        Epi<EM_GLU> E{(bf16_t*)(ws + WS_ACT), nullptr, nullptr, nullptr, nullptr, nullptr, nullptr, nullptr, SSQP(LAYER ? 3 : 1), nullptr, nullptr, nullptr};
        pg8::gemm_phase<Epi<EM_GLU>, pg8::StaticOrder, true, true>(lds3, g, S, E); } }
    GRID_SYNC();
    { PHASE_VARS
      if (PH(19)) { pg8::Gemm g{(const bf16_t*)(ws + WS_ACT), (const bf16_t*)(ws + (LAYER ? WS_W_D1 : WS_W_D0)), TT, 1024, FFH}; pg8::StaticOrder S; S.init(TT, 1024, G, bx);
        if constexpr (LAYER == 0) {
            Epi<EM_RES, true> E{nullptr, nullptr, nullptr, out, nullptr, nullptr, nullptr, nullptr, nullptr, SSQP(2), (bf16_t*)(ws + WS_XBB), ap->in[10]};
            pg8::gemm_phase<Epi<EM_RES, true>, pg8::StaticOrder, true, true>(lds3, g, S, E);
        } else {
            Epi<EM_RES> E{nullptr, nullptr, nullptr, out, nullptr, nullptr, nullptr, nullptr, nullptr, nullptr, nullptr, nullptr};
            pg8::gemm_phase<Epi<EM_RES>, pg8::StaticOrder, true, true>(lds3, g, S, E); } } }
}

__global__ void __launch_bounds__(512, 2) mega_fwd(Args a_unused) {
    extern __shared__ __attribute__((aligned(16))) unsigned char lds[];
    LAS3 unsigned char* lds3 = (LAS3 unsigned char*)lds;
    { if (threadIdx.x < 32) ((LAS3 unsigned*)(lds3 + MISC_OFF))[threadIdx.x] = 0u;
      __syncthreads();
      CArgsP ap0 = (CArgsP)__builtin_amdgcn_kernarg_segment_ptr();
      (void)xcd_barrier_post((unsigned*)(ap0->ws + WS_CTL) + CW_BAR, (volatile LAS3 unsigned*)(lds3 + MISC_OFF)); }
    { PHASE_VARS
      if (PH(0)) p_fold(ap->in[3], ap->in[4], ap->in[6], (float*)(ws + WS_FOLDF), (float*)(ws + WS_FOLDG), (float*)lds, gw, NGW, lane);
      if (PH(1)) { p_dft((bf16_t*)(ws + WS_C4), (bf16_t*)(ws + WS_S4), 4096, 12, gt, NGT); p_dft((bf16_t*)(ws + WS_C2), (bf16_t*)(ws + WS_S2), 2048, 11, gt, NGT); }
      if (gt < 2048) { const int idx = gt >> 5, i = gt & 31; const float inv = powf(10000.f, -(float)(2 * i) * (1.f / 64.f)); const float ang = (float)idx * inv;
          ((float2*)(ws + WS_ROPE))[gt] = make_float2((float)cos((double)ang), (float)sin((double)ang)); }
      for (int i = gt; i < 3 * TT; i += NGT) SSQP(1)[i] = 0.f;
      if (PH(2)) p_norm(ap->in[0], ap->in[1], ap->in[2], (bf16_t*)(ws + WS_XBB), SSQP(0), gw, NGW, lane); }
    GRID_SYNC_CG();
    { PHASE_VARS
      if (PH(3)) { float* scr = (float*)(lds + wave * 16384);
      const float* win = ap->in[3];
      for (int it = gw; it < 11776; it += NGW) { int r = it;
          if (tr_mat<0>(r, win, 2080, 0, 1024, 256, (bf16_t*)(ws + WS_W_AB1), 0, 0.125f, scr, lane)) continue;
          if (tr_mat<0>(r, win, 2080, 256, 1024, 1280, (bf16_t*)(ws + WS_W_AB1), 256, 1.f, scr, lane)) continue;
          if (tr_mat<0>(r, (const float*)(ws + WS_FOLDG), 512, 0, 1024, 512, (bf16_t*)(ws + WS_W_AB1), 1536, 1.f, scr, lane)) continue;
          if (tr_mat<0>(r, (const float*)(ws + WS_FOLDF), 1024, 0, 1024, 1024, (bf16_t*)(ws + WS_W_FT), 0, 1.f, scr, lane)) continue;
          if (tr_mat<0>(r, ap->in[9], 1024, 0, 1024, 1024, (bf16_t*)(ws + WS_W_ABO), 0, 1.f, scr, lane)) continue;
          if (tr_mat<1>(r, ap->in[16], FFH, 0, 1024, FFH, (bf16_t*)(ws + WS_W_GU0), 0, 1.f, scr, lane)) continue;
          if (tr_mat<2>(r, ap->in[17], FFH, 0, 1024, FFH, (bf16_t*)(ws + WS_W_GU0), 0, 1.f, scr, lane)) continue;
          if (tr_mat<0>(r, ap->in[18], 1024, 0, FFH, 1024, (bf16_t*)(ws + WS_W_D0), 0, 1.f, scr, lane)) continue;
          if (tr_mat<0>(r, ap->in[11], 1536, 0, 1024, 1536, (bf16_t*)(ws + WS_W_QKV), 0, 1.f, scr, lane)) continue;
          if (tr_mat<0>(r, ap->in[14], 1024, 0, 1024, 1024, (bf16_t*)(ws + WS_W_CO), 0, 1.f, scr, lane)) continue;
          if (tr_mat<1>(r, ap->in[16] + (size_t)1024 * FFH, FFH, 0, 1024, FFH, (bf16_t*)(ws + WS_W_GU1), 0, 1.f, scr, lane)) continue;
          if (tr_mat<2>(r, ap->in[17] + (size_t)1024 * FFH, FFH, 0, 1024, FFH, (bf16_t*)(ws + WS_W_GU1), 0, 1.f, scr, lane)) continue;
          if (tr_mat<0>(r, ap->in[18] + (size_t)1024 * FFH, 1024, 0, FFH, 1024, (bf16_t*)(ws + WS_W_D1), 0, 1.f, scr, lane)) continue;
      } } }
    GRID_SYNC();
    { PHASE_VARS
      if (PH(4)) { pg8::Gemm g{(const bf16_t*)(ws + WS_XBB), (const bf16_t*)(ws + WS_W_AB1), TT, 2048, 1024}; pg8::StaticOrder S; S.init(TT, 2048, G, bx);
        Epi<EM_AB1> E{(bf16_t*)(ws + WS_QKVR), nullptr, nullptr, (float*)(ws + WS_G), nullptr, nullptr, ap->in[5], ap->in[7], SSQP(0), nullptr, nullptr, nullptr};
        pg8::gemm_phase<Epi<EM_AB1>, pg8::StaticOrder, true, true>(lds3, g, S, E); } }
    { PHASE_VARS
      if (PH(5)) { pg8::Gemm g{(const bf16_t*)(ws + WS_W_FT), (const bf16_t*)(ws + WS_XBB), 1024, TT, 1024}; pg8::StaticOrder S; S.init(1024, TT, G, bx);
        Epi<EM_AB1T> E{(bf16_t*)((unsigned char*)out + OUT_YTPC), (bf16_t*)((unsigned char*)out + OUT_YTSC), nullptr, nullptr, nullptr, nullptr, nullptr, nullptr, SSQP(0), nullptr, nullptr, nullptr};
        pg8::gemm_phase<Epi<EM_AB1T>, pg8::StaticOrder, true, true>(lds3, g, S, E); } }
    GRID_SYNC();
    { PHASE_VARS
      if (PH(6)) { pg8::Gemm g{(const bf16_t*)(ws + WS_C4), (const bf16_t*)((unsigned char*)out + OUT_YTPC), 2048, 4096, 4096}; pg8::StaticOrder S; S.init(2048, 4096, G, bx);
        Epi<EM_FNETP> E{(bf16_t*)(ws + WS_PCP), nullptr, nullptr, nullptr, nullptr, nullptr, nullptr, nullptr, nullptr, nullptr, nullptr, nullptr};
        pg8::gemm_phase<Epi<EM_FNETP>, pg8::StaticOrder, true, true>(lds3, g, S, E); } }
    { PHASE_VARS
      if (PH(6)) { pg8::Gemm g{(const bf16_t*)(ws + WS_S4), (const bf16_t*)((unsigned char*)out + OUT_YTPS), 2048, 4096, 4096}; pg8::StaticOrder S; S.init(2048, 4096, G, (bx + G / 2) % G);
        Epi<EM_FNETP> E{(bf16_t*)(ws + WS_PSP), nullptr, nullptr, nullptr, nullptr, nullptr, nullptr, nullptr, nullptr, nullptr, nullptr, nullptr};
        pg8::gemm_phase<Epi<EM_FNETP>, pg8::StaticOrder, true, true>(lds3, g, S, E); } }
    { PHASE_VARS
      if (PH(7)) { pg8::Gemm g{(const bf16_t*)(ws + WS_C2), (const bf16_t*)((unsigned char*)out + OUT_YTSC), 1024, 4096, 2048}; pg8::StaticOrder S; S.init(1024, 4096, G, (bx + G / 2) % G);
        Epi<EM_FNETS> E{(bf16_t*)(ws + WS_PCS), nullptr, nullptr, nullptr, nullptr, nullptr, nullptr, nullptr, nullptr, nullptr, nullptr, nullptr};
        pg8::gemm_phase<Epi<EM_FNETS>, pg8::StaticOrder, true, true>(lds3, g, S, E); } }
    { PHASE_VARS
      if (PH(7)) { pg8::Gemm g{(const bf16_t*)(ws + WS_S2), (const bf16_t*)((unsigned char*)out + OUT_YTSS), 1024, 4096, 2048}; pg8::StaticOrder S; S.init(1024, 4096, G, (bx + G / 4) % G);
        Epi<EM_FNETS> E{(bf16_t*)(ws + WS_PSS), nullptr, nullptr, nullptr, nullptr, nullptr, nullptr, nullptr, nullptr, nullptr, nullptr, nullptr};
        pg8::gemm_phase<Epi<EM_FNETS>, pg8::StaticOrder, true, true>(lds3, g, S, E); } }
    { PHASE_VARS
      if (PH(8)) { const int half = G / 2;
        if (bx < half) { for (int item = bx; item < 2048; item += half) gla_a_item(item, (const bf16_t*)(ws + WS_QKVR), (const float*)(ws + WS_G), (bf16_t*)((unsigned char*)out + OUT_DST), (float*)(ws + WS_DEC), lds, tid, wave, lane); }
        else { for (int item = 2048 + bx - half; item < 3072; item += half) gla_a_item(item, (const bf16_t*)(ws + WS_QKVR), (const float*)(ws + WS_G), (bf16_t*)((unsigned char*)out + OUT_DST), (float*)(ws + WS_DEC), lds, tid, wave, lane); } } }
    GRID_SYNC();
    { PHASE_VARS
      if (PH(9)) for (int g2 = gt; g2 < 131072; g2 += NGT) p_scan((bf16_t*)((unsigned char*)out + OUT_DST), (const float*)(ws + WS_DEC), g2);
      p_fcombine((const bf16_t*)(ws + WS_PCP), (const bf16_t*)(ws + WS_PSP), H, 0, 4096, 11, gt, NGT);
      p_fcombine((const bf16_t*)(ws + WS_PCS), (const bf16_t*)(ws + WS_PSS), H, TP, 2048, 10, gt, NGT);
      p_fmid((const bf16_t*)((unsigned char*)out + OUT_YTPC), H, 0, 4096, gw, NGW, lane);
      p_fmid((const bf16_t*)((unsigned char*)out + OUT_YTSC), H, TP, 2048, gw, NGW, lane); }
    GRID_SYNC();
    { PHASE_VARS
      if (PH(10)) for (int item = bx; item < 3072; item += G)
          gla_c_item(item, (const bf16_t*)(ws + WS_QKVR), (const float*)(ws + WS_G), (const bf16_t*)((unsigned char*)out + OUT_DST), ap->in[8], H, lds, tid, wave, lane); }
    GRID_SYNC();
    { PHASE_VARS
      if (PH(11)) { pg8::Gemm g{H, (const bf16_t*)(ws + WS_W_ABO), TT, 1024, 1024}; pg8::StaticOrder S; S.init(TT, 1024, G, bx);
        Epi<EM_RESIN, true> E{nullptr, nullptr, nullptr, out, ap->in[0], ap->in[1], nullptr, nullptr, nullptr, SSQP(1), (bf16_t*)(ws + WS_XBA), ap->in[15]};
        pg8::gemm_phase<Epi<EM_RESIN, true>, pg8::StaticOrder, true, true>(lds3, g, S, E); } }
    GRID_SYNC();
    ffn_block<0>(lds3);
    GRID_SYNC();
    { PHASE_VARS
      if (PH(13)) { pg8::Gemm g{(const bf16_t*)(ws + WS_XBB), (const bf16_t*)(ws + WS_W_QKV), TT, 1536, 1024}; pg8::StaticOrder S; S.init(TT, 1536, G, bx);
        Epi<EM_QKV> E{(bf16_t*)(ws + WS_Q), (bf16_t*)(ws + WS_K), (bf16_t*)(ws + WS_V), nullptr, nullptr, nullptr, nullptr, nullptr, SSQP(2), nullptr, nullptr, nullptr};
        pg8::gemm_phase<Epi<EM_QKV>, pg8::StaticOrder, true, true>(lds3, g, S, E); } }
    GRID_SYNC();
    { PHASE_VARS
      if (PH(14)) p_qkrope((bf16_t*)(ws + WS_Q), (bf16_t*)(ws + WS_K), ap->in[12], ap->in[13], (const float2*)(ws + WS_ROPE), gw, NGW, lane); }
    GRID_SYNC();
    { PHASE_VARS
      if (PH(15)) { const int vx = bx & 7, vi = bx >> 3;
        bf16_t* Qb = (bf16_t*)(ws + WS_Q); bf16_t* Kb = (bf16_t*)(ws + WS_K); bf16_t* Vb = (bf16_t*)(ws + WS_V); bf16_t* AO = (bf16_t*)(ws + WS_AO);
        for (int i6 = 0; i6 < (PROBE_ATTN ? 12 : 6); ++i6) { const int i = i6 % 6;
            int b, kvh, hq, qb, row0, seq;
            if (i < 4) { const int combo = vx * 2 + (i >> 1), u = (i & 1) * 32 + vi; b = combo >> 1; kvh = combo & 1; hq = kvh * 4 + (u >> 4); qb = u & 15; row0 = b * 4096; seq = 4096; }
            else { const int combo = vx * 2 + (i - 4), u = vi; b = combo >> 1; kvh = combo & 1; hq = kvh * 4 + (u >> 3); qb = u & 7; row0 = TP + b * 2048; seq = 2048; }
            attn::attn_dense_body<attn::bf16>(Qb + (size_t)(row0 + qb * 256) * 1024 + hq * 128, Kb + (size_t)row0 * 256 + kvh * 128, Vb + (size_t)row0 * 256 + kvh * 128,
                                              AO + (size_t)(row0 + qb * 256) * 1024 + hq * 128, seq, (char*)lds);
            __syncthreads();
        } } }
    GRID_SYNC();
    { PHASE_VARS
      if (PH(16)) { pg8::Gemm g{(const bf16_t*)(ws + WS_AO), (const bf16_t*)(ws + WS_W_CO), TT, 1024, 1024}; pg8::StaticOrder S; S.init(TT, 1024, G, bx);
        Epi<EM_RES, true> E{nullptr, nullptr, nullptr, out, nullptr, nullptr, nullptr, nullptr, nullptr, SSQP(3), (bf16_t*)(ws + WS_XBA), ap->in[15] + 1024};
        pg8::gemm_phase<Epi<EM_RES, true>, pg8::StaticOrder, true, true>(lds3, g, S, E); } }
    GRID_SYNC();
    ffn_block<1>(lds3);
}

extern "C" void kernel_launch(void* const* d_in, const int* in_sizes, int n_in, void* d_out, int out_size, void* d_ws, size_t ws_size, hipStream_t stream) {
    static int grid = 0;
    if (grid == 0) {
        int dev = 0, cus = 0, per_cu = 0;
        if (n_in != 19 || out_size != TT * DM || ws_size < WS_END) { fprintf(stderr, "kernel_launch: unexpected shapes: n_in %d out %d ws %zu (need %zu)\n", n_in, out_size, ws_size, (size_t)WS_END); grid = -1; return; }
        if (hipGetDevice(&dev) != hipSuccess || hipDeviceGetAttribute(&cus, hipDeviceAttributeMultiprocessorCount, dev) != hipSuccess) { fprintf(stderr, "kernel_launch: device query failed\n"); grid = -1; return; }
        if (hipFuncSetAttribute((const void*)mega_fwd, hipFuncAttributeMaxDynamicSharedMemorySize, LDS_BYTES) != hipSuccess) { fprintf(stderr, "kernel_launch: hipFuncSetAttribute failed\n"); grid = -1; return; }
        if (hipOccupancyMaxActiveBlocksPerMultiprocessor(&per_cu, (const void*)mega_fwd, 512, LDS_BYTES) != hipSuccess || per_cu < 1) fprintf(stderr, "kernel_launch: occupancy query reports %d blocks per CU\n", per_cu);
        (void)hipGetLastError();
        if (cus != 256) { fprintf(stderr, "kernel_launch: built for a 256-CU device, found %d\n", cus); grid = -1; return; }
        grid = 256;
    }
    if (grid < 0) return;
    if (hipMemsetAsync((char*)d_ws + WS_CTL, 0, CTL_BYTES, stream) != hipSuccess) { fprintf(stderr, "kernel_launch: memset failed\n"); return; }
    Args a{};
    for (int i = 0; i < 19; ++i) a.in[i] = (const float*)d_in[i];
    a.out = (float*)d_out; a.ws = (unsigned char*)d_ws;
    void* args[] = {&a};
    const hipError_t e = hipLaunchCooperativeKernel((const void*)mega_fwd, dim3(grid), dim3(512), args, LDS_BYTES, stream);
    if (e != hipSuccess) fprintf(stderr, "kernel_launch: cooperative launch failed: %s\n", hipGetErrorString(e));
}
```

Measured before the change: 4.211 ms.

## Prefetch next GLA item's global loads into registers and use LDS-only barriers

GLA phase A and C loops now load the next item's gate, q/k/v, state and residual data into a register struct while the current item computes, so global latency overlaps with compute. __syncthreads is replaced by an LDS-only waitcnt plus s_barrier, so in-flight prefetch loads are not drained at each barrier. logsig and silu switch to fast log/reciprocal intrinsics. A PROBE_MASK repeat macro is added for timing experiments and is inactive by default. The prefetch raises register pressure and may lower occupancy.

```diff
diff --git a/kernel.hip b/kernel.hip
--- a/kernel.hip
+++ b/kernel.hip
@@ -205,8 +205,8 @@
     for (int o = 1; o < 64; o <<= 1) v += __shfl_xor(v, o);
     return v;
 }
-DEVI float logsig(float z) { return fminf(z, 0.f) - log1pf(__expf(-fabsf(z))); }
-DEVI float silu(float z) { return z / (1.f + __expf(-z)); }
+DEVI float logsig(float z) { return fminf(z, 0.f) - __logf(1.f + __expf(-fabsf(z))); }
+DEVI float silu(float z) { return z * __builtin_amdgcn_rcpf(1.f + __expf(-z)); }
 
 enum { EM_AB1, EM_AB1T, EM_FNETP, EM_FNETS, EM_RESIN, EM_RES, EM_GLU, EM_QKV };
 template <int MODE, bool NEXT = false> struct Epi {
@@ -404,47 +404,60 @@
 DEVI int crow(int r, int hi) { return (r & 3) + 8 * (r >> 2) + 4 * hi; }
 DEVI bf16x8 ldf(const unsigned char* base, int row, int ks, int hi) { return *(const bf16x8*)(base + row * GP + ks * 32 + hi * 16); }
 
-DEVI void gla_prefix(const float* G, int tok0, int h, float* SEG, int tid, float (&bF)[8], float (&bB)[8], float& totF, float& totB) {
+#define LBAR() do { asm volatile("s_waitcnt lgkmcnt(0)" ::: "memory"); __builtin_amdgcn_s_barrier(); asm volatile("" ::: "memory"); } while (0)
+struct GlaLd { float gf[8], gb[8]; bf16_t qh[8], kh[8], vh[16]; u32x4 sp[4]; u32x4 r0, r1; };
+template <bool FULL> DEVI void gla_load(GlaLd& L, int item, const bf16_t* QKVR, const float* G, const bf16_t* DST, int tid) {
+    const int n = item >> 2, h = item & 3, tok0 = n * 64, d = tid & 63, sg = tid >> 6, e = tid & 127, s4 = tid >> 7;
+#pragma unroll
+    for (int i = 0; i < 8; ++i) { const float* p = G + (size_t)(tok0 + 8 * sg + i) * 512 + h * 64 + d; L.gf[i] = p[0]; L.gb[i] = p[256]; }
+#pragma unroll
+    for (int i = 0; i < 8; ++i) { const bf16_t* tr = QKVR + (size_t)(tok0 + 8 * sg + i) * 1536 + h * 64 + d; if (FULL) L.qh[i] = tr[0]; L.kh[i] = tr[256]; }
+#pragma unroll
+    for (int i = 0; i < 16; ++i) L.vh[i] = QKVR[(size_t)(tok0 + 16 * s4 + i) * 1536 + 512 + h * 128 + e];
+    if (FULL) {
+#pragma unroll
+        for (int p = 0; p < 2; ++p) { const int row = (tid >> 3) + 64 * p, c = tid & 7;
+            L.sp[2 * p] = *(const u32x4*)(DST + (size_t)(item * 2) * 8192 + row * 64 + c * 8); L.sp[2 * p + 1] = *(const u32x4*)(DST + (size_t)(item * 2 + 1) * 8192 + row * 64 + c * 8); }
+        const int i = tid >> 3, s8 = tid & 7; const bf16_t* rp = QKVR + (size_t)(tok0 + i) * 1536 + 1024 + h * 128 + 16 * s8;
+        L.r0 = *(const u32x4*)rp; L.r1 = *(const u32x4*)(rp + 8);
+    }
+}
+DEVI void gla_prefix(const GlaLd& L, float* SEG, int tid, float (&bF)[8], float (&bB)[8], float& totF, float& totB) {
     const int d = tid & 63, sg = tid >> 6;
-    float gf[8], gb[8];
-#pragma unroll
-    for (int i = 0; i < 8; ++i) { const float* p = G + (size_t)(tok0 + 8 * sg + i) * 512 + h * 64 + d; gf[i] = p[0]; gb[i] = p[256]; }
-    bF[0] = gf[0];
-#pragma unroll
-    for (int i = 1; i < 8; ++i) bF[i] = bF[i - 1] + gf[i];
-    bB[7] = gb[7];
-#pragma unroll
-    for (int i = 6; i >= 0; --i) bB[i] = bB[i + 1] + gb[i];
+    bF[0] = L.gf[0];
+#pragma unroll
+    for (int i = 1; i < 8; ++i) bF[i] = bF[i - 1] + L.gf[i];
+    bB[7] = L.gb[7];
+#pragma unroll
+    for (int i = 6; i >= 0; --i) bB[i] = bB[i + 1] + L.gb[i];
     SEG[sg * 64 + d] = bF[7]; SEG[512 + sg * 64 + d] = bB[0];
-    __syncthreads();
+    LBAR();
     float offF = 0.f, offB = 0.f; totF = 0.f; totB = 0.f;
 #pragma unroll
     for (int s = 0; s < 8; ++s) { const float a = SEG[s * 64 + d], b = SEG[512 + s * 64 + d]; totF += a; totB += b; if (s < sg) offF += a; if (s > sg) offB += b; }
 #pragma unroll
     for (int i = 0; i < 8; ++i) { bF[i] += offF; bB[i] += offB; }
 }
-DEVI void gla_stage_vt(const bf16_t* QKVR, int tok0, int h, unsigned char* VT, int tid) {
+DEVI void gla_stage_vt(const GlaLd& L, unsigned char* VT, int tid) {
     const int e = tid & 127, s4 = tid >> 7;
     unsigned w[8];
 #pragma unroll
-    for (int i = 0; i < 8; ++i) {
-        const unsigned lo = QKVR[(size_t)(tok0 + 16 * s4 + 2 * i) * 1536 + 512 + h * 128 + e], hi = QKVR[(size_t)(tok0 + 16 * s4 + 2 * i + 1) * 1536 + 512 + h * 128 + e];
-        w[i] = lo | (hi << 16); }
+    for (int i = 0; i < 8; ++i) w[i] = (unsigned)L.vh[2 * i] | ((unsigned)L.vh[2 * i + 1] << 16);
     u32x4 a = {w[0], w[1], w[2], w[3]}, b = {w[4], w[5], w[6], w[7]};
     *(u32x4*)(VT + e * GP + s4 * 32) = a; *(u32x4*)(VT + e * GP + s4 * 32 + 16) = b;
 }
-DEVI void gla_a_item(int item, const bf16_t* QKVR, const float* G, bf16_t* DST, float* DEC, unsigned char* lds, int tid, int wave, int lane) {
-    const int n = item >> 2, h = item & 3, tok0 = n * 64, d = tid & 63, sg = tid >> 6;
+DEVI void gla_a_item(const GlaLd& L, int item, bf16_t* DST, float* DEC, unsigned char* lds, int tid, int wave, int lane) {
+    const int d = tid & 63, sg = tid >> 6;
     float bF[8], bB[8], totF, totB;
-    gla_prefix(G, tok0, h, (float*)(lds + L_SEG), tid, bF, bB, totF, totB);
+    gla_prefix(L, (float*)(lds + L_SEG), tid, bF, bB, totF, totB);
     float kf[8], kb[8];
 #pragma unroll
-    for (int i = 0; i < 8; ++i) { const float kk = bf2f(QKVR[(size_t)(tok0 + 8 * sg + i) * 1536 + 256 + h * 64 + d]); kf[i] = kk * __expf(totF - bF[i]); kb[i] = kk * __expf(totB - bB[i]); }
+    for (int i = 0; i < 8; ++i) { const float kk = bf2f(L.kh[i]); kf[i] = kk * __expf(totF - bF[i]); kb[i] = kk * __expf(totB - bB[i]); }
     { u32x4 a = {pk2(kf[0], kf[1]), pk2(kf[2], kf[3]), pk2(kf[4], kf[5]), pk2(kf[6], kf[7])}, b = {pk2(kb[0], kb[1]), pk2(kb[2], kb[3]), pk2(kb[4], kb[5]), pk2(kb[6], kb[7])};
       *(u32x4*)(lds + L_KDF + d * GP + sg * 16) = a; *(u32x4*)(lds + L_KDB + d * GP + sg * 16) = b; }
     if (sg == 0) { DEC[(size_t)(item * 2) * 64 + d] = __expf(totF); DEC[(size_t)(item * 2 + 1) * 64 + d] = __expf(totB); }
-    gla_stage_vt(QKVR, tok0, h, lds + L_VT, tid);
-    __syncthreads();
+    gla_stage_vt(L, lds + L_VT, tid);
+    LBAR();
     { const int dir = wave >> 2, et = wave & 3, r32 = lane & 31, hi = lane >> 5;
       const unsigned char* KD = lds + (dir ? L_KDB : L_KDF);
       f32x16 c0 = {}, c1 = {};
@@ -455,7 +468,7 @@
 #pragma unroll
       for (int q = 0; q < 4; ++q) { u32x2 w0 = {pk2(c0[4 * q], c0[4 * q + 1]), pk2(c0[4 * q + 2], c0[4 * q + 3])}, w1 = {pk2(c1[4 * q], c1[4 * q + 1]), pk2(c1[4 * q + 2], c1[4 * q + 3])};
           *(u32x2*)(dst + 8 * q) = w0; *(u32x2*)(dst + 32 + 8 * q) = w1; } }
-    __syncthreads();
+    LBAR();
 }
 DEVI void p_scan(bf16_t* DST, const float* DEC, int gt) {
     const int combo = gt >> 10, el = gt & 1023, e = el >> 3, d0 = (el & 7) * 8;
@@ -479,21 +492,20 @@
             S[6] = dc1[u][2] * S[6] + __uint_as_float(ds[u][3] << 16); S[7] = dc1[u][3] * S[7] + __uint_as_float(ds[u][3] & 0xffff0000u); }
     }
 }
-DEVI void gla_c_item(int item, const bf16_t* QKVR, const float* G, const bf16_t* DST, const float* outg, bf16_t* MIX, unsigned char* lds, int tid, int wave, int lane) {
+DEVI void gla_c_item(const GlaLd& L, int item, const float* outg, bf16_t* MIX, unsigned char* lds, int tid, int wave, int lane) {
     const int n = item >> 2, h = item & 3, tok0 = n * 64, d = tid & 63, sg = tid >> 6, r32 = lane & 31, hi = lane >> 5;
     float bF[8], bB[8], totF, totB;
-    gla_prefix(G, tok0, h, (float*)(lds + L_SEG), tid, bF, bB, totF, totB);
+    gla_prefix(L, (float*)(lds + L_SEG), tid, bF, bB, totF, totB);
     bf16_t* QF = (bf16_t*)(lds + L_QF); bf16_t* QB = (bf16_t*)(lds + L_QB); bf16_t* KF = (bf16_t*)(lds + L_KF); bf16_t* KB = (bf16_t*)(lds + L_KB);
 #pragma unroll
-    for (int i = 0; i < 8; ++i) { const bf16_t* tr = QKVR + (size_t)(tok0 + 8 * sg + i) * 1536 + h * 64 + d; const float qv = bf2f(tr[0]), kv = bf2f(tr[256]);
+    for (int i = 0; i < 8; ++i) { const float qv = bf2f(L.qh[i]), kv = bf2f(L.kh[i]);
         const int o = (8 * sg + i) * (GP / 2) + d;
         QF[o] = f2bf(qv * __expf(bF[i])); KF[o] = f2bf(kv * __expf(-bF[i])); QB[o] = f2bf(qv * __expf(bB[i])); KB[o] = f2bf(kv * __expf(-bB[i])); }
-    gla_stage_vt(QKVR, tok0, h, lds + L_VT, tid);
+    gla_stage_vt(L, lds + L_VT, tid);
 #pragma unroll
     for (int p = 0; p < 2; ++p) { const int row = (tid >> 3) + 64 * p, c = tid & 7;
-        *(u32x4*)(lds + L_SPF + row * GP + c * 16) = *(const u32x4*)(DST + (size_t)(item * 2) * 8192 + row * 64 + c * 8);
-        *(u32x4*)(lds + L_SPB + row * GP + c * 16) = *(const u32x4*)(DST + (size_t)(item * 2 + 1) * 8192 + row * 64 + c * 8); }
-    __syncthreads();
+        *(u32x4*)(lds + L_SPF + row * GP + c * 16) = L.sp[2 * p]; *(u32x4*)(lds + L_SPB + row * GP + c * 16) = L.sp[2 * p + 1]; }
+    LBAR();
     { const int dir = wave >> 2, it = (wave >> 1) & 1, jt = wave & 1;
       const unsigned char* Qd = lds + (dir ? L_QB : L_QF); const unsigned char* Kd = lds + (dir ? L_KB : L_KF);
       f32x16 c = {};
@@ -503,7 +515,7 @@
       const int j = 32 * jt + r32;
 #pragma unroll
       for (int r = 0; r < 16; ++r) { const int i = 32 * it + crow(r, hi); const bool keep = dir ? (j >= i) : (j <= i); AT[i * (GP / 2) + j] = f2bf(keep ? c[r] : 0.f); } }
-    __syncthreads();
+    LBAR();
     { const int it = wave >> 2, et = wave & 3;
       f32x16 o = {};
 #pragma unroll
@@ -513,11 +525,11 @@
           for (int ks = 0; ks < 4; ++ks) o = __builtin_amdgcn_mfma_f32_32x32x16_bf16(ldf(AT, 32 * it + r32, ks, hi), ldf(lds + L_VT, 32 * et + r32, ks, hi), o, 0, 0, 0);
 #pragma unroll
           for (int ks = 0; ks < 4; ++ks) o = __builtin_amdgcn_mfma_f32_32x32x16_bf16(ldf(Qd, 32 * it + r32, ks, hi), ldf(SPd, 32 * et + r32, ks, hi), o, 0, 0, 0); }
-      __syncthreads();
+      LBAR();
       float* OB = (float*)lds;
 #pragma unroll
       for (int r = 0; r < 16; ++r) OB[(32 * it + crow(r, hi)) * 132 + 32 * et + r32] = o[r]; }
-    __syncthreads();
+    LBAR();
     { const int i = tid >> 3, s8 = tid & 7; const float* OB = (const float*)lds + i * 132 + 16 * s8;
       f32x4 v[4]; float ss = 0.f;
 #pragma unroll
@@ -525,7 +537,7 @@
       ss += __shfl_xor(ss, 1); ss += __shfl_xor(ss, 2); ss += __shfl_xor(ss, 4);
       const float rstd = rsqrtf(ss * (1.f / 128.f) + EPS);
       const int tok = tok0 + i;
-      const u32x4 r0 = *(const u32x4*)(QKVR + (size_t)tok * 1536 + 1024 + h * 128 + 16 * s8), r1 = *(const u32x4*)(QKVR + (size_t)tok * 1536 + 1024 + h * 128 + 16 * s8 + 8);
+      const u32x4 r0 = L.r0, r1 = L.r1;
       float y[16];
 #pragma unroll
       for (int q = 0; q < 4; ++q) { const f32x4 g = *(const f32x4*)(outg + 16 * s8 + 4 * q);
@@ -535,7 +547,7 @@
       u32x4 a = {pk2(y[0], y[1]), pk2(y[2], y[3]), pk2(y[4], y[5]), pk2(y[6], y[7])}, b = {pk2(y[8], y[9]), pk2(y[10], y[11]), pk2(y[12], y[13]), pk2(y[14], y[15])};
       bf16_t* mp = MIX + (size_t)tok * 1024 + h * 128 + 16 * s8;
       *(u32x4*)mp = a; *(u32x4*)(mp + 8) = b; }
-    __syncthreads();
+    LBAR();
 }
 
 DEVI void p_qkrope(bf16_t* Q, bf16_t* K, const float* qg, const float* kg, const float2* rope, int gw, int NGW, int lane) {
@@ -792,6 +804,10 @@
 #ifndef PROBE_GLU
 #define PROBE_GLU 0
 #endif
+#ifndef PROBE_MASK
+#define PROBE_MASK 0u
+#endif
+#define REP(b) for (int rep__ = 0; rep__ < 1 + (int)((PROBE_MASK >> (b)) & 1u); ++rep__)
 #ifndef PROBE_ATTN
 #define PROBE_ATTN 0
 #endif
@@ -832,15 +848,15 @@
       CArgsP ap0 = (CArgsP)__builtin_amdgcn_kernarg_segment_ptr();
       (void)xcd_barrier_post((unsigned*)(ap0->ws + WS_CTL) + CW_BAR, (volatile LAS3 unsigned*)(lds3 + MISC_OFF)); }
     { PHASE_VARS
-      if (PH(0)) p_fold(ap->in[3], ap->in[4], ap->in[6], (float*)(ws + WS_FOLDF), (float*)(ws + WS_FOLDG), (float*)lds, gw, NGW, lane);
-      if (PH(1)) { p_dft((bf16_t*)(ws + WS_C4), (bf16_t*)(ws + WS_S4), 4096, 12, gt, NGT); p_dft((bf16_t*)(ws + WS_C2), (bf16_t*)(ws + WS_S2), 2048, 11, gt, NGT); }
+      REP(0) if (PH(0)) p_fold(ap->in[3], ap->in[4], ap->in[6], (float*)(ws + WS_FOLDF), (float*)(ws + WS_FOLDG), (float*)lds, gw, NGW, lane);
+      REP(0) if (PH(1)) { p_dft((bf16_t*)(ws + WS_C4), (bf16_t*)(ws + WS_S4), 4096, 12, gt, NGT); p_dft((bf16_t*)(ws + WS_C2), (bf16_t*)(ws + WS_S2), 2048, 11, gt, NGT); }
       if (gt < 2048) { const int idx = gt >> 5, i = gt & 31; const float inv = powf(10000.f, -(float)(2 * i) * (1.f / 64.f)); const float ang = (float)idx * inv;
           ((float2*)(ws + WS_ROPE))[gt] = make_float2((float)cos((double)ang), (float)sin((double)ang)); }
       for (int i = gt; i < 3 * TT; i += NGT) SSQP(1)[i] = 0.f;
-      if (PH(2)) p_norm(ap->in[0], ap->in[1], ap->in[2], (bf16_t*)(ws + WS_XBB), SSQP(0), gw, NGW, lane); }
+      REP(0) if (PH(2)) p_norm(ap->in[0], ap->in[1], ap->in[2], (bf16_t*)(ws + WS_XBB), SSQP(0), gw, NGW, lane); }
     GRID_SYNC_CG();
     { PHASE_VARS
-      if (PH(3)) { float* scr = (float*)(lds + wave * 16384);
+      REP(3) if (PH(3)) { float* scr = (float*)(lds + wave * 16384);
       const float* win = ap->in[3];
       for (int it = gw; it < 11776; it += NGW) { int r = it;
           if (tr_mat<0>(r, win, 2080, 0, 1024, 256, (bf16_t*)(ws + WS_W_AB1), 0, 0.125f, scr, lane)) continue;
@@ -859,34 +875,38 @@
       } } }
     GRID_SYNC();
     { PHASE_VARS
-      if (PH(4)) { pg8::Gemm g{(const bf16_t*)(ws + WS_XBB), (const bf16_t*)(ws + WS_W_AB1), TT, 2048, 1024}; pg8::StaticOrder S; S.init(TT, 2048, G, bx);
+      REP(4) if (PH(4)) { pg8::Gemm g{(const bf16_t*)(ws + WS_XBB), (const bf16_t*)(ws + WS_W_AB1), TT, 2048, 1024}; pg8::StaticOrder S; S.init(TT, 2048, G, bx);
         Epi<EM_AB1> E{(bf16_t*)(ws + WS_QKVR), nullptr, nullptr, (float*)(ws + WS_G), nullptr, nullptr, ap->in[5], ap->in[7], SSQP(0), nullptr, nullptr, nullptr};
         pg8::gemm_phase<Epi<EM_AB1>, pg8::StaticOrder, true, true>(lds3, g, S, E); } }
     { PHASE_VARS
-      if (PH(5)) { pg8::Gemm g{(const bf16_t*)(ws + WS_W_FT), (const bf16_t*)(ws + WS_XBB), 1024, TT, 1024}; pg8::StaticOrder S; S.init(1024, TT, G, bx);
+      REP(5) if (PH(5)) { pg8::Gemm g{(const bf16_t*)(ws + WS_W_FT), (const bf16_t*)(ws + WS_XBB), 1024, TT, 1024}; pg8::StaticOrder S; S.init(1024, TT, G, bx);
         Epi<EM_AB1T> E{(bf16_t*)((unsigned char*)out + OUT_YTPC), (bf16_t*)((unsigned char*)out + OUT_YTSC), nullptr, nullptr, nullptr, nullptr, nullptr, nullptr, SSQP(0), nullptr, nullptr, nullptr};
         pg8::gemm_phase<Epi<EM_AB1T>, pg8::StaticOrder, true, true>(lds3, g, S, E); } }
     GRID_SYNC();
     { PHASE_VARS
-      if (PH(6)) { pg8::Gemm g{(const bf16_t*)(ws + WS_C4), (const bf16_t*)((unsigned char*)out + OUT_YTPC), 2048, 4096, 4096}; pg8::StaticOrder S; S.init(2048, 4096, G, bx);
+      REP(6) if (PH(6)) { pg8::Gemm g{(const bf16_t*)(ws + WS_C4), (const bf16_t*)((unsigned char*)out + OUT_YTPC), 2048, 4096, 4096}; pg8::StaticOrder S; S.init(2048, 4096, G, bx);
         Epi<EM_FNETP> E{(bf16_t*)(ws + WS_PCP), nullptr, nullptr, nullptr, nullptr, nullptr, nullptr, nullptr, nullptr, nullptr, nullptr, nullptr};
         pg8::gemm_phase<Epi<EM_FNETP>, pg8::StaticOrder, true, true>(lds3, g, S, E); } }
     { PHASE_VARS
-      if (PH(6)) { pg8::Gemm g{(const bf16_t*)(ws + WS_S4), (const bf16_t*)((unsigned char*)out + OUT_YTPS), 2048, 4096, 4096}; pg8::StaticOrder S; S.init(2048, 4096, G, (bx + G / 2) % G);
+      REP(6) if (PH(6)) { pg8::Gemm g{(const bf16_t*)(ws + WS_S4), (const bf16_t*)((unsigned char*)out + OUT_YTPS), 2048, 4096, 4096}; pg8::StaticOrder S; S.init(2048, 4096, G, (bx + G / 2) % G);
         Epi<EM_FNETP> E{(bf16_t*)(ws + WS_PSP), nullptr, nullptr, nullptr, nullptr, nullptr, nullptr, nullptr, nullptr, nullptr, nullptr, nullptr};
         pg8::gemm_phase<Epi<EM_FNETP>, pg8::StaticOrder, true, true>(lds3, g, S, E); } }
     { PHASE_VARS
-      if (PH(7)) { pg8::Gemm g{(const bf16_t*)(ws + WS_C2), (const bf16_t*)((unsigned char*)out + OUT_YTSC), 1024, 4096, 2048}; pg8::StaticOrder S; S.init(1024, 4096, G, (bx + G / 2) % G);
+      REP(6) if (PH(7)) { pg8::Gemm g{(const bf16_t*)(ws + WS_C2), (const bf16_t*)((unsigned char*)out + OUT_YTSC), 1024, 4096, 2048}; pg8::StaticOrder S; S.init(1024, 4096, G, (bx + G / 2) % G);
         Epi<EM_FNETS> E{(bf16_t*)(ws + WS_PCS), nullptr, nullptr, nullptr, nullptr, nullptr, nullptr, nullptr, nullptr, nullptr, nullptr, nullptr};
         pg8::gemm_phase<Epi<EM_FNETS>, pg8::StaticOrder, true, true>(lds3, g, S, E); } }
     { PHASE_VARS
-      if (PH(7)) { pg8::Gemm g{(const bf16_t*)(ws + WS_S2), (const bf16_t*)((unsigned char*)out + OUT_YTSS), 1024, 4096, 2048}; pg8::StaticOrder S; S.init(1024, 4096, G, (bx + G / 4) % G);
+      REP(6) if (PH(7)) { pg8::Gemm g{(const bf16_t*)(ws + WS_S2), (const bf16_t*)((unsigned char*)out + OUT_YTSS), 1024, 4096, 2048}; pg8::StaticOrder S; S.init(1024, 4096, G, (bx + G / 4) % G);
         Epi<EM_FNETS> E{(bf16_t*)(ws + WS_PSS), nullptr, nullptr, nullptr, nullptr, nullptr, nullptr, nullptr, nullptr, nullptr, nullptr, nullptr};
         pg8::gemm_phase<Epi<EM_FNETS>, pg8::StaticOrder, true, true>(lds3, g, S, E); } }
     { PHASE_VARS
-      if (PH(8)) { const int half = G / 2;
-        if (bx < half) { for (int item = bx; item < 2048; item += half) gla_a_item(item, (const bf16_t*)(ws + WS_QKVR), (const float*)(ws + WS_G), (bf16_t*)((unsigned char*)out + OUT_DST), (float*)(ws + WS_DEC), lds, tid, wave, lane); }
-        else { for (int item = 2048 + bx - half; item < 3072; item += half) gla_a_item(item, (const bf16_t*)(ws + WS_QKVR), (const float*)(ws + WS_G), (bf16_t*)((unsigned char*)out + OUT_DST), (float*)(ws + WS_DEC), lds, tid, wave, lane); } } }
+      REP(8) if (PH(8)) { const int half = G / 2;
+        const bf16_t* QKVR = (const bf16_t*)(ws + WS_QKVR); const float* Gb = (const float*)(ws + WS_G); bf16_t* DST = (bf16_t*)((unsigned char*)out + OUT_DST); float* DEC = (float*)(ws + WS_DEC);
+        const int first = bx < half ? bx : 2048 + bx - half, last = bx < half ? 2048 : 3072;
+        GlaLd A; gla_load<false>(A, first, QKVR, Gb, DST, tid);
+        for (int item = first; item < last; item += half) { GlaLd B; const int nx = item + half < last ? item + half : item;
+            gla_load<false>(B, nx, QKVR, Gb, DST, tid);
+            gla_a_item(A, item, DST, DEC, lds, tid, wave, lane); A = B; } } }
     GRID_SYNC();
     { PHASE_VARS
       if (PH(9)) for (int g2 = gt; g2 < 131072; g2 += NGT) p_scan((bf16_t*)((unsigned char*)out + OUT_DST), (const float*)(ws + WS_DEC), g2);
@@ -896,8 +916,11 @@
       p_fmid((const bf16_t*)((unsigned char*)out + OUT_YTSC), H, TP, 2048, gw, NGW, lane); }
     GRID_SYNC();
     { PHASE_VARS
-      if (PH(10)) for (int item = bx; item < 3072; item += G)
-          gla_c_item(item, (const bf16_t*)(ws + WS_QKVR), (const float*)(ws + WS_G), (const bf16_t*)((unsigned char*)out + OUT_DST), ap->in[8], H, lds, tid, wave, lane); }
+      REP(10) if (PH(10)) { const bf16_t* QKVR = (const bf16_t*)(ws + WS_QKVR); const float* Gb = (const float*)(ws + WS_G); const bf16_t* DST = (const bf16_t*)((unsigned char*)out + OUT_DST);
+        GlaLd A; gla_load<true>(A, bx, QKVR, Gb, DST, tid);
+        for (int item = bx; item < 3072; item += G) { GlaLd B; const int nx = item + G < 3072 ? item + G : item;
+            gla_load<true>(B, nx, QKVR, Gb, DST, tid);
+            gla_c_item(A, item, ap->in[8], H, lds, tid, wave, lane); A = B; } } }
     GRID_SYNC();
     { PHASE_VARS
       if (PH(11)) { pg8::Gemm g{H, (const bf16_t*)(ws + WS_W_ABO), TT, 1024, 1024}; pg8::StaticOrder S; S.init(TT, 1024, G, bx);
```

New measurement: 3.979 ms. -5.5%, faster.
